# Kernel tuning notes

Measured on AMD Instinct MI355X. Metric: run time of the kernel, lower is better.

Reference implementation:

```python
"""One inference step of a 1-layer hybrid streaming encoder (parallel head groups).

Layer: x += W_out [DiffAttn(h) ; ConformerConv(h)],  h = RMSNorm(x)  (one combined input projection W_in)
       x += relu(RMSNorm(x) W_up)^2 W_down;  final RMSNorm.
Frames are grouped in chunks of CHUNK=64; every mixer is chunk-causal.

Inputs:
  x_prompt   (BATCH, SEQ, D_MODEL)            first SEQ frames of BATCH new streams (positions 0..SEQ-1)
  x_sample   (DEC_BATCH, DEC_SEQ, D_MODEL)    next frames of DEC_BATCH running streams (positions PAST_LEN..)
  cache_k    (DEPTH, DEC_BATCH, PAST_LEN, N_HEADS_A, 2*HEAD_DIM_A)   [k1 | k2] rows of the differential attention
  cache_v    (DEPTH, DEC_BATCH, PAST_LEN, N_HEADS_A, V_DIM_A)
  state_conv (DEPTH, DEC_BATCH, CONV_WIDTH-1, WIDTH_B)               last GLU outputs feeding the depthwise conv
  weights (see setup_inputs)
Returns the tuple
  (y_prompt  (BATCH, SEQ, D_MODEL),
   y_sample  (DEC_BATCH, DEC_SEQ, D_MODEL),
   k_prompt  (DEPTH, BATCH, SEQ, N_HEADS_A, 2*HEAD_DIM_A),
   v_prompt  (DEPTH, BATCH, SEQ, N_HEADS_A, V_DIM_A),
   conv_prompt (DEPTH, BATCH, CONV_WIDTH-1, WIDTH_B),
   k_sample  (DEPTH, DEC_BATCH, DEC_SEQ, N_HEADS_A, 2*HEAD_DIM_A),
   v_sample  (DEPTH, DEC_BATCH, DEC_SEQ, N_HEADS_A, V_DIM_A),
   conv_sample (DEPTH, DEC_BATCH, CONV_WIDTH-1, WIDTH_B))
"""
import math
import jax, jax.numpy as jnp
from jax import lax

D_MODEL = 1024
BATCH = 16
SEQ = 2048
DEPTH = 1
DEC_BATCH = 32
DEC_SEQ = 32
PAST_LEN = 2048

CHUNK = 64
Q_BLOCK = 128
N_HEADS_A = D_MODEL // 256
HEAD_DIM_A = 64
V_DIM_A = 2 * HEAD_DIM_A
QK_WIDTH = N_HEADS_A * 2 * HEAD_DIM_A
WIDTH_A = N_HEADS_A * V_DIM_A
WIDTH_B = D_MODEL - WIDTH_A
A_COLS = 2 * QK_WIDTH + WIDTH_A
IN_COLS = A_COLS + 2 * WIDTH_B
CONV_WIDTH = 31
CONV_PAD = CONV_WIDTH - 1
D_FF = 4 * D_MODEL
N_BUCKETS = 32
MAX_DISTANCE = 128
EPS = 1e-6
NEG_INF = -1e30


def _rms_norm(x, g):
    xf = x.astype(jnp.float32)
    y = xf * lax.rsqrt(jnp.mean(xf * xf, axis=-1, keepdims=True) + EPS)
    return (y * g.astype(jnp.float32)).astype(x.dtype)


def _layer_norm(x, g, b):
    xf = x.astype(jnp.float32)
    mu = jnp.mean(xf, axis=-1, keepdims=True)
    var = jnp.mean(jnp.square(xf - mu), axis=-1, keepdims=True)
    y = (xf - mu) * lax.rsqrt(var + EPS)
    return (y * g.astype(jnp.float32) + b.astype(jnp.float32)).astype(x.dtype)


def _rel_bucket(rel):
    half = N_BUCKETS // 2
    max_exact = half // 2
    n = -rel
    ret = jnp.where(n < 0, half, 0)
    n = jnp.abs(n)
    nf = jnp.maximum(n, 1).astype(jnp.float32)
    large = max_exact + (jnp.log(nf / max_exact) / math.log(MAX_DISTANCE / max_exact)
                         * (half - max_exact)).astype(jnp.int32)
    large = jnp.minimum(large, half - 1)
    return ret + jnp.where(n < max_exact, n, large)


def _diff_attention(q, k, v, past_len, rel_bias, lam, subln_g, lam_init):
    B, T = q.shape[0], q.shape[1]
    n_keys = k.shape[1]
    scale = HEAD_DIM_A ** -0.5
    qh = q.reshape(B, T, N_HEADS_A, 2, HEAD_DIM_A) * scale
    kh = k.reshape(B, n_keys, N_HEADS_A, 2, HEAD_DIM_A)
    outs = []
    for start in range(0, T, Q_BLOCK):
        stop = min(start + Q_BLOCK, T)
        k_end = past_len + stop
        q_pos = past_len + jnp.arange(start, stop)
        k_pos = jnp.arange(k_end)
        bias = rel_bias[_rel_bucket(k_pos[None, :] - q_pos[:, None])]
        bias = jnp.transpose(bias, (2, 0, 1)).astype(jnp.float32)
        mask = (k_pos[None, :] // CHUNK) <= (q_pos[:, None] // CHUNK)
        s = jnp.einsum('bqhmd,bkhmd->bhmqk', qh[:, start:stop], kh[:, :k_end]).astype(jnp.float32)
        s = jnp.where(mask, s + bias[None, :, None], NEG_INF)
        p = jax.nn.softmax(s, axis=-1)
        attn = p[:, :, 0] - lam * p[:, :, 1]
        outs.append(jnp.einsum('bhqk,bkhd->bqhd', attn.astype(v.dtype), v[:, :k_end]))
    o = jnp.concatenate(outs, axis=1)
    o = _rms_norm(o, subln_g) * (1.0 - lam_init)
    return o.reshape(B, T, WIDTH_A)


def _causal_depthwise_conv(u_full, w_dw, b_dw):
    y = lax.conv_general_dilated(u_full, w_dw[:, None, :].astype(u_full.dtype), window_strides=(1,),
                                 padding='VALID', dimension_numbers=('NWC', 'WIO', 'NWC'),
                                 feature_group_count=WIDTH_B)
    return y + b_dw


def _layer(x, past_k, past_v, conv_prefix, rel_bias, lam_init, ln1_g, w_in, lq1, lk1, lq2, lk2,
           subln_g, w_dw, b_dw, cln_g, cln_b, w_out, ln2_g, w_up, w_down):
    B, T, _ = x.shape
    h = _rms_norm(x, ln1_g)
    proj = h @ w_in
    q = proj[..., :QK_WIDTH].reshape(B, T, N_HEADS_A, 2 * HEAD_DIM_A)
    k = proj[..., QK_WIDTH:2 * QK_WIDTH].reshape(B, T, N_HEADS_A, 2 * HEAD_DIM_A)
    v = proj[..., 2 * QK_WIDTH:A_COLS].reshape(B, T, N_HEADS_A, V_DIM_A)
    u = proj[..., A_COLS:A_COLS + WIDTH_B] * jax.nn.sigmoid(proj[..., A_COLS + WIDTH_B:])
    if past_k is None:
        past_len, k_all, v_all = 0, k, v
    else:
        past_len = past_k.shape[1]
        k_all = jnp.concatenate([past_k, k], axis=1)
        v_all = jnp.concatenate([past_v, v], axis=1)
    f32 = jnp.float32
    lam = (jnp.exp(jnp.sum(lq1.astype(f32) * lk1.astype(f32)))
           - jnp.exp(jnp.sum(lq2.astype(f32) * lk2.astype(f32))) + lam_init)
    a = _diff_attention(q, k_all, v_all, past_len, rel_bias, lam, subln_g, lam_init)
    u_full = jnp.concatenate([conv_prefix.astype(u.dtype), u], axis=1)
    c = _layer_norm(_causal_depthwise_conv(u_full, w_dw, b_dw), cln_g, cln_b)
    c = c * jax.nn.sigmoid(c)
    x = x + jnp.concatenate([a, c], axis=-1) @ w_out
    h2 = _rms_norm(x, ln2_g)
    x = x + jnp.square(jax.nn.relu(h2 @ w_up)) @ w_down
    return x, k, v, u_full[:, -CONV_PAD:]


def setup_inputs(seed: int = 0) -> dict:
    key = jax.random.key(seed)
    ks = jax.random.split(key, 24)
    n = jax.random.normal
    f = jnp.float32
    H = N_HEADS_A
    return {
        'x_prompt': n(ks[0], (BATCH, SEQ, D_MODEL), f),
        'x_sample': n(ks[1], (DEC_BATCH, DEC_SEQ, D_MODEL), f),
        'cache_k': n(ks[2], (DEPTH, DEC_BATCH, PAST_LEN, H, 2 * HEAD_DIM_A), f),
        'cache_v': n(ks[3], (DEPTH, DEC_BATCH, PAST_LEN, H, V_DIM_A), f),
        'state_conv': 0.5 * n(ks[4], (DEPTH, DEC_BATCH, CONV_PAD, WIDTH_B), f),
        'rel_bias': 0.5 * n(ks[5], (N_BUCKETS, H), f),
        'ln1_g': 1.0 + 0.05 * n(ks[6], (DEPTH, D_MODEL), f),
        'w_in': n(ks[7], (DEPTH, D_MODEL, IN_COLS), f) * D_MODEL ** -0.5,
        'lambda_q1': 0.1 * n(ks[8], (DEPTH, HEAD_DIM_A), f),
        'lambda_k1': 0.1 * n(ks[9], (DEPTH, HEAD_DIM_A), f),
        'lambda_q2': 0.1 * n(ks[10], (DEPTH, HEAD_DIM_A), f),
        'lambda_k2': 0.1 * n(ks[11], (DEPTH, HEAD_DIM_A), f),
        'subln_g': 1.0 + 0.05 * n(ks[12], (DEPTH, V_DIM_A), f),
        'w_dw': n(ks[13], (DEPTH, CONV_WIDTH, WIDTH_B), f) * CONV_WIDTH ** -0.5,
        'b_dw': 0.02 * n(ks[14], (DEPTH, WIDTH_B), f),
        'conv_ln_g': 1.0 + 0.05 * n(ks[15], (DEPTH, WIDTH_B), f),
        'conv_ln_b': 0.02 * n(ks[16], (DEPTH, WIDTH_B), f),
        'w_out': n(ks[17], (DEPTH, WIDTH_A + WIDTH_B, D_MODEL), f) * (WIDTH_A + WIDTH_B) ** -0.5,
        'ln2_g': 1.0 + 0.05 * n(ks[18], (DEPTH, D_MODEL), f),
        'w_up': n(ks[19], (DEPTH, D_MODEL, D_FF), f) * D_MODEL ** -0.5,
        'w_down': n(ks[20], (DEPTH, D_FF, D_MODEL), f) * D_FF ** -0.5,
        'ln_f_g': 1.0 + 0.05 * n(ks[21], (D_MODEL,), f),
    }


def reference(x_prompt, x_sample, cache_k, cache_v, state_conv, rel_bias, ln1_g, w_in,
              lambda_q1, lambda_k1, lambda_q2, lambda_k2, subln_g, w_dw, b_dw, conv_ln_g,
              conv_ln_b, w_out, ln2_g, w_up, w_down, ln_f_g):
    yp, ys = x_prompt, x_sample
    kp, vp, cp, ksm, vsm, csm = [], [], [], [], [], []
    for l in range(DEPTH):
        lam_init = 0.8 - 0.6 * math.exp(-0.3 * l)
        wts = (ln1_g[l], w_in[l], lambda_q1[l], lambda_k1[l], lambda_q2[l], lambda_k2[l],
               subln_g[l], w_dw[l], b_dw[l], conv_ln_g[l], conv_ln_b[l], w_out[l], ln2_g[l],
               w_up[l], w_down[l])
        zero_prefix = jnp.zeros((yp.shape[0], CONV_PAD, WIDTH_B), yp.dtype)
        yp, k1, v1, c1 = _layer(yp, None, None, zero_prefix, rel_bias, lam_init, *wts)
        ys, k2, v2, c2 = _layer(ys, cache_k[l], cache_v[l], state_conv[l], rel_bias, lam_init, *wts)
        kp.append(k1); vp.append(v1); cp.append(c1)
        ksm.append(k2); vsm.append(v2); csm.append(c2)
    yp = _rms_norm(yp, ln_f_g)
    ys = _rms_norm(ys, ln_f_g)
    return (yp, ys, jnp.stack(kp), jnp.stack(vp), jnp.stack(cp), jnp.stack(ksm), jnp.stack(vsm), jnp.stack(csm))
```

## Files before the change

kernel.hip:

```cpp
#include <hip/hip_runtime.h>
#include <hip/hip_bf16.h>
#include <cstdio>
#include <cstdint>
#include <cmath>
namespace pg8 {
#define PG8_LAS __attribute__((address_space(3)))
typedef unsigned short bf16_t;
typedef short bf16x8 __attribute__((ext_vector_type(8)));
typedef float f32x4 __attribute__((ext_vector_type(4)));
typedef unsigned u32x4 __attribute__((ext_vector_type(4)));
constexpr int BM = 256, BK = 64, HALF = 128, HTB = HALF * BK * 2  , STAGE_BYTES = 8 * HTB, NXCD = 8, WGM = 8;

__host__ __device__ __forceinline__ int lds_byte(int r, int c) { const int st = (r >> 4) * 2 + (c >> 5), rr = r & 15, cc = c & 31, ob = rr * 64 + cc * 2; return st * 1024 + (ob ^ (((ob >> 9) & 1) << 5)); }
__host__ __device__ __forceinline__ void stage_rc(int b, int& R, int& C) { const int st = b / 1024, sb = b % 1024, swz = sb ^ (((sb >> 9) & 1) << 5); R = (st >> 1) * 16 + swz / 64; C = (st & 1) * 32 + (swz % 64) / 2; }
__host__ __device__ __forceinline__ int perm32(int rho) { const int n = rho >> 4, i = rho & 15; return 8 * (i >> 2) + 4 * n + (i & 3); }

struct Unit { int pm, pn; };
struct Gemm { const bf16_t* A; const bf16_t* Bt; int M, N, K; };

struct StaticOrder {
    int nM, nN, nwg, G, c;
    __host__ __device__ void init(int M, int N, int G_, int c_) { nM = M / BM; nN = N / BM; nwg = nM * nN; G = G_; c = c_; }
    __host__ __device__ bool next(int i, Unit& u) const {
        const long L = (long)i * G + c; if (L >= nwg) return false;
        int wgid = (int)L; { const int q = nwg / NXCD, r = nwg % NXCD, xcd = wgid % NXCD, off = wgid / NXCD; wgid = (xcd < r ? xcd * (q + 1) : r * (q + 1) + (xcd - r) * q) + off; }
        const int nig = WGM * nN, gid = wgid / nig, fm = gid * WGM, gsz = (nM - fm) < WGM ? (nM - fm) : WGM;
        u.pm = fm + ((wgid % nig) % gsz); u.pn = (wgid % nig) / gsz; return true;
    }
    __device__ __forceinline__ void a_ready(const Unit&) const {}
    __device__ __forceinline__ void done(const Unit&) const {}
};


__device__ __forceinline__ unsigned cvt_pk_bf16(float lo, float hi) { unsigned r; asm volatile("v_cvt_pk_bf16_f32 %0, %1, %2" : "=v"(r) : "v"(lo), "v"(hi)); return r; }
__device__ __forceinline__ u32x4 pack8(const f32x4 v0, const f32x4 v1) { u32x4 w; w.x = cvt_pk_bf16(v0[0], v0[1]); w.y = cvt_pk_bf16(v0[2], v0[3]); w.z = cvt_pk_bf16(v1[0], v1[1]); w.w = cvt_pk_bf16(v1[2], v1[3]); return w; }
__device__ __forceinline__ float sigmoidf_fast(float g) { return __builtin_amdgcn_rcpf(1.0f + __builtin_amdgcn_exp2f(-1.4426950408889634f * g)); }

constexpr int PROMPT_ROWS = 32768;
constexpr int KC_ROWS = 2112;

struct EpiProj {
    static constexpr bool PERM = true, AFTER_DRAIN = false;
    bf16_t *Q, *Kp, *Vp, *Kc, *Vc, *U; float *okp, *ovp, *oks, *ovs; float qscale;
    __device__ __forceinline__ void operator()(const f32x4 (&acc)[2][2][4][2], const Unit& u, int wr, int wc, int fr, int fq) const {
        const int pn = u.pn; const bool sample = u.pm >= PROMPT_ROWS / BM;
        const int row0 = u.pm * BM + wr * 64 + fr, cl = wc * 32 + 8 * fq;
        if (pn < 2) {
#pragma unroll
            for (int ai = 0; ai < 2; ++ai)
#pragma unroll
                for (int m = 0; m < 4; ++m) { bf16_t* rp = Q + (size_t)(row0 + ai * HALF + m * 16) * 512 + pn * 256 + cl;
#pragma unroll
                    for (int bj = 0; bj < 2; ++bj) *(u32x4*)(rp + bj * HALF) = pack8(acc[ai][bj][m][0] * qscale, acc[ai][bj][m][1] * qscale); }
        } else if (pn < 6) {
            const bool isV = pn >= 4; const int c0 = (pn & 1) * 256 + cl;
#pragma unroll
            for (int ai = 0; ai < 2; ++ai)
#pragma unroll
                for (int m = 0; m < 4; ++m) { const int R = row0 + ai * HALF + m * 16;
                    if (!sample) { bf16_t* bp = (isV ? Vp : Kp) + (size_t)R * 512 + c0; float* fp = (isV ? ovp : okp) + (size_t)R * 512 + c0;
#pragma unroll
                        for (int bj = 0; bj < 2; ++bj) { const f32x4 v0 = acc[ai][bj][m][0], v1 = acc[ai][bj][m][1];
                            *(u32x4*)(bp + bj * HALF) = pack8(v0, v1); *(f32x4*)(fp + bj * HALF) = v0; *(f32x4*)(fp + bj * HALF + 4) = v1; } }
                    else { float* fp = (isV ? ovs : oks) + (size_t)(R - PROMPT_ROWS) * 512 + c0;
#pragma unroll
                        for (int bj = 0; bj < 2; ++bj) { *(f32x4*)(fp + bj * HALF) = acc[ai][bj][m][0]; *(f32x4*)(fp + bj * HALF + 4) = acc[ai][bj][m][1]; } } }
        } else {
            const int c0 = (pn - 6) * 128 + cl;
#pragma unroll
            for (int ai = 0; ai < 2; ++ai)
#pragma unroll
                for (int m = 0; m < 4; ++m) { const int R = row0 + ai * HALF + m * 16; f32x4 o0, o1;
#pragma unroll
                    for (int i = 0; i < 4; ++i) { o0[i] = acc[ai][0][m][0][i] * sigmoidf_fast(acc[ai][1][m][0][i]); o1[i] = acc[ai][0][m][1][i] * sigmoidf_fast(acc[ai][1][m][1][i]); }
                    *(u32x4*)(U + (size_t)R * 512 + c0) = pack8(o0, o1); }
        }
    }
};
struct EpiRes1 {
    static constexpr bool PERM = true, AFTER_DRAIN = false;
    const float* resP; const float* resS; bf16_t* XB; float* ssq;
    __device__ __forceinline__ void operator()(const f32x4 (&acc)[2][2][4][2], const Unit& u, int wr, int wc, int fr, int fq) const {
        const int row0 = u.pm * BM + wr * 64 + fr, col0 = u.pn * BM + wc * 32 + 8 * fq;
        const float* rbase = (u.pm >= PROMPT_ROWS / BM) ? resS - (size_t)PROMPT_ROWS * 1024 : resP;
#pragma unroll
        for (int ai = 0; ai < 2; ++ai)
#pragma unroll
            for (int m = 0; m < 4; ++m) { const int R = row0 + ai * HALF + m * 16; const size_t off = (size_t)R * 1024 + col0; float q = 0.f;
#pragma unroll
                for (int bj = 0; bj < 2; ++bj) { const f32x4 r0 = *(const f32x4*)(rbase + off + bj * HALF), r1 = *(const f32x4*)(rbase + off + bj * HALF + 4);
                    const f32x4 v0 = r0 + acc[ai][bj][m][0], v1 = r1 + acc[ai][bj][m][1];
                    q += (v0[0] * v0[0] + v0[1] * v0[1]) + (v0[2] * v0[2] + v0[3] * v0[3]) + (v1[0] * v1[0] + v1[1] * v1[1]) + (v1[2] * v1[2] + v1[3] * v1[3]);
                    *(u32x4*)(XB + off + bj * HALF) = pack8(v0, v1); }
                q += __shfl_xor(q, 16); q += __shfl_xor(q, 32);
                if (fq == 0) ssq[(size_t)R * 16 + u.pn * 4 + wc] = q; }
    }
};
struct EpiRelu2 {
    static constexpr bool PERM = true, AFTER_DRAIN = false;
    bf16_t* O; int ldc; const float* ssq; float eps;
    __device__ __forceinline__ void operator()(const f32x4 (&acc)[2][2][4][2], const Unit& u, int wr, int wc, int fr, int fq) const {
        const int row0 = u.pm * BM + wr * 64 + fr, col0 = u.pn * BM + wc * 32 + 8 * fq;
#pragma unroll
        for (int ai = 0; ai < 2; ++ai)
#pragma unroll
            for (int m = 0; m < 4; ++m) { const int R = row0 + ai * HALF + m * 16; const f32x4* sp = (const f32x4*)(ssq + (size_t)R * 16);
                const f32x4 s0 = sp[0], s1 = sp[1], s2 = sp[2], s3 = sp[3]; const f32x4 st = (s0 + s1) + (s2 + s3);
                const float rstd = 1.0f / sqrtf(((st[0] + st[1]) + (st[2] + st[3])) * (1.0f / 1024.0f) + eps);
                bf16_t* rp = O + (size_t)R * ldc + col0;
#pragma unroll
                for (int bj = 0; bj < 2; ++bj) { f32x4 v0 = acc[ai][bj][m][0], v1 = acc[ai][bj][m][1];
#pragma unroll
                    for (int i = 0; i < 4; ++i) { const float a = fmaxf(v0[i], 0.f) * rstd, b = fmaxf(v1[i], 0.f) * rstd; v0[i] = a * a; v1[i] = b * b; }
                    *(u32x4*)(rp + bj * HALF) = pack8(v0, v1); } }
    }
};
struct EpiRes2 {
    static constexpr bool PERM = true, AFTER_DRAIN = false;
    const bf16_t* XB; float* out;
    __device__ __forceinline__ void operator()(const f32x4 (&acc)[2][2][4][2], const Unit& u, int wr, int wc, int fr, int fq) const {
        const int row0 = u.pm * BM + wr * 64 + fr, col0 = u.pn * BM + wc * 32 + 8 * fq;
#pragma unroll
        for (int ai = 0; ai < 2; ++ai)
#pragma unroll
            for (int m = 0; m < 4; ++m) { const size_t off = (size_t)(row0 + ai * HALF + m * 16) * 1024 + col0;
#pragma unroll
                for (int bj = 0; bj < 2; ++bj) { const u32x4 w = *(const u32x4*)(XB + off + bj * HALF); f32x4 r0, r1;
                    r0[0] = __builtin_bit_cast(float, w.x << 16); r0[1] = __builtin_bit_cast(float, w.x & 0xffff0000u); r0[2] = __builtin_bit_cast(float, w.y << 16); r0[3] = __builtin_bit_cast(float, w.y & 0xffff0000u);
                    r1[0] = __builtin_bit_cast(float, w.z << 16); r1[1] = __builtin_bit_cast(float, w.z & 0xffff0000u); r1[2] = __builtin_bit_cast(float, w.w << 16); r1[3] = __builtin_bit_cast(float, w.w & 0xffff0000u);
                    *(f32x4*)(out + off + bj * HALF) = r0 + acc[ai][bj][m][0]; *(f32x4*)(out + off + bj * HALF + 4) = r1 + acc[ai][bj][m][1]; } }
    }
};

template <class Epi, class Sched, bool ALIGN_EPI = false, bool SP2 = false>
__device__ __forceinline__ void gemm_phase(PG8_LAS unsigned char* lds, const Gemm g, const Sched& S, const Epi& E) {
    const int tid = threadIdx.x, wid = __builtin_amdgcn_readfirstlane(tid >> 6), lane = tid & 63, wr = wid >> 2, wc = wid & 3, fr = lane & 15, fq = lane >> 4;
    const int K = g.K, nt = K / BK;
    unsigned voffA[2], voffB[2];
#pragma unroll
    for (int i = 0; i < 2; ++i) { int R, C; stage_rc(tid * 16 + i * 8192, R, C); const int Rb = Epi::PERM ? ((R & ~31) + perm32(R & 31)) : R;
        voffA[i] = (unsigned)(R * K + C) * 2u; voffB[i] = (unsigned)(Rb * K + C) * 2u; }
    const size_t kstep = (size_t)(BK * 2);
    const size_t hstep = (size_t)HALF * K * 2;
    const size_t tstep = 2 * hstep;
    const unsigned ldsw = (unsigned)wid * 1024u;
    const int aoff = lds_byte(wr * 64 + fr, fq * 8), boff = lds_byte(wc * 32 + fr, fq * 8);
#define PG8_SA(b, h) (((b) * 2 + (h)) * HTB)
#define PG8_SB(b, h) ((4 + (b) * 2 + (h)) * HTB)
#define PG8_STAGE(bufoff, gbase, voff) do { _Pragma("unroll") for (int _i = 0; _i < 2; ++_i) \
        __builtin_amdgcn_global_load_lds((const unsigned*)((const char*)(gbase) + (voff)[_i]), (PG8_LAS unsigned*)(lds + (bufoff) + ldsw + _i * 8192), 16, 0, 0); } while (0)
#define PG8_LDA(dst, b, h) do { _Pragma("unroll") for (int m = 0; m < 4; ++m) _Pragma("unroll") for (int k = 0; k < 2; ++k) dst[m][k] = *(const PG8_LAS bf16x8*)(lds + PG8_SA(b, h) + aoff + m * 2048 + k * 1024); } while (0)
#define PG8_LDB(dst, b, h) do { _Pragma("unroll") for (int n = 0; n < 2; ++n) _Pragma("unroll") for (int k = 0; k < 2; ++k) dst[n][k] = *(const PG8_LAS bf16x8*)(lds + PG8_SB(b, h) + boff + n * 2048 + k * 1024); } while (0)
#define PG8_MMA(ai, bj, At, Bt) do { __builtin_amdgcn_s_setprio(1); _Pragma("unroll") for (int m = 0; m < 4; ++m) _Pragma("unroll") for (int n = 0; n < 2; ++n) _Pragma("unroll") for (int k = 0; k < 2; ++k) \
        acc[ai][bj][m][n] = __builtin_amdgcn_mfma_f32_16x16x32_bf16(Bt[n][k], At[m][k], acc[ai][bj][m][n], 0, 0, 0); __builtin_amdgcn_s_setprio(0); } while (0)
#define PG8_WAIT_V(n) asm volatile("s_waitcnt vmcnt(" #n ")" ::: "memory")
#define PG8_WAIT_L(n) asm volatile("s_waitcnt lgkmcnt(" #n ")" ::: "memory")
#define PG8_BAR __builtin_amdgcn_s_barrier()
#define PG8_SCHED __builtin_amdgcn_sched_barrier(0)
    Unit cur, nxt; int ui = 0;
    if (!S.next(0, cur)) return;
    f32x4 acc[2][2][4][2];
#pragma unroll
    for (int a = 0; a < 2; ++a)
#pragma unroll
        for (int b = 0; b < 2; ++b)
#pragma unroll
            for (int m = 0; m < 4; ++m)
#pragma unroll
                for (int n = 0; n < 2; ++n) acc[a][b][m][n] = (f32x4){0.f, 0.f, 0.f, 0.f};
    bf16x8 At[4][2], B0[2][2], B1[2][2];
    const char* cA = (const char*)g.A + (size_t)cur.pm * tstep; const char* cB = (const char*)g.Bt + (size_t)cur.pn * tstep;
    S.a_ready(cur);
    if constexpr (SP2) {
        PG8_STAGE(PG8_SB(0, 0), cB, voffB); PG8_STAGE(PG8_SB(0, 1), cB + hstep, voffB); PG8_STAGE(PG8_SA(0, 0), cA, voffA); PG8_STAGE(PG8_SA(0, 1), cA + hstep, voffA);
        if (wr == 1) PG8_BAR;
        PG8_WAIT_V(2); PG8_BAR;
        PG8_STAGE(PG8_SB(1, 0), cB + kstep, voffB); PG8_STAGE(PG8_SA(1, 0), cA + kstep, voffA); PG8_STAGE(PG8_SB(1, 1), cB + hstep + kstep, voffB);
        PG8_WAIT_V(6); PG8_BAR;
    } else {
        PG8_STAGE(PG8_SB(0, 0), cB, voffB); PG8_STAGE(PG8_SA(0, 0), cA, voffA); PG8_STAGE(PG8_SB(0, 1), cB + hstep, voffB); PG8_STAGE(PG8_SA(0, 1), cA + hstep, voffA);
        if (wr == 1) PG8_BAR;
        PG8_WAIT_V(4); PG8_BAR;
        PG8_STAGE(PG8_SB(1, 0), cB + kstep, voffB); PG8_STAGE(PG8_SA(1, 0), cA + kstep, voffA); PG8_STAGE(PG8_SB(1, 1), cB + hstep + kstep, voffB);
        PG8_WAIT_V(6); PG8_BAR;
    }
    for (;;) {
        const bool has_next = S.next(ui + 1, nxt);
        const char* nA = has_next ? (const char*)g.A + (size_t)nxt.pm * tstep : cA; const char* nB = has_next ? (const char*)g.Bt + (size_t)nxt.pn * tstep : cB;
        for (int t = 0; t < nt; t += 2) {
            const bool last = (t == nt - 2);
            const char* a1 = cA + (size_t)(t + 1) * kstep;
            const char* a2 = last ? nA : cA + (size_t)(t + 2) * kstep; const char* b2 = last ? nB : cB + (size_t)(t + 2) * kstep;
            const char* a3 = a2 + kstep; const char* b3 = b2 + kstep;
            if (last && has_next) S.a_ready(nxt);
            if constexpr (SP2) {
            PG8_LDB(B0, 0, 0); PG8_LDB(B1, 0, 1); PG8_SCHED; PG8_LDA(At, 0, 0); PG8_STAGE(PG8_SA(1, 1), a1 + hstep, voffA);
            PG8_WAIT_V(8); PG8_WAIT_L(0); PG8_BAR; PG8_MMA(0, 0, At, B0); PG8_MMA(0, 1, At, B1); PG8_BAR; PG8_SCHED;
            PG8_LDA(At, 0, 1); PG8_STAGE(PG8_SB(0, 0), b2, voffB); PG8_STAGE(PG8_SB(0, 1), b2 + hstep, voffB); PG8_STAGE(PG8_SA(0, 0), a2, voffA);
            PG8_WAIT_V(8); PG8_WAIT_L(0); PG8_BAR; PG8_MMA(1, 0, At, B0); PG8_MMA(1, 1, At, B1); PG8_BAR; PG8_SCHED;
            PG8_LDB(B0, 1, 0); PG8_LDB(B1, 1, 1); PG8_SCHED; PG8_LDA(At, 1, 0); PG8_STAGE(PG8_SA(0, 1), a2 + hstep, voffA);
            PG8_WAIT_V(8); PG8_WAIT_L(0); PG8_BAR; PG8_MMA(0, 0, At, B0); PG8_MMA(0, 1, At, B1); PG8_BAR; PG8_SCHED;
            PG8_LDA(At, 1, 1); PG8_STAGE(PG8_SB(1, 0), b3, voffB); PG8_STAGE(PG8_SB(1, 1), b3 + hstep, voffB); PG8_STAGE(PG8_SA(1, 0), a3, voffA);
            PG8_WAIT_V(8); PG8_WAIT_L(0); PG8_BAR; PG8_MMA(1, 0, At, B0); PG8_MMA(1, 1, At, B1); PG8_BAR; PG8_SCHED;
            } else {
            PG8_LDB(B0, 0, 0); PG8_SCHED; PG8_LDA(At, 0, 0); PG8_STAGE(PG8_SA(1, 1), a1 + hstep, voffA);
            PG8_WAIT_L(8); PG8_BAR; PG8_WAIT_L(0); PG8_MMA(0, 0, At, B0); PG8_BAR; PG8_SCHED;
            PG8_LDB(B1, 0, 1); PG8_STAGE(PG8_SB(0, 0), b2, voffB);
            PG8_BAR; PG8_WAIT_L(0); PG8_MMA(0, 1, At, B1); PG8_BAR;
            PG8_LDA(At, 0, 1); PG8_STAGE(PG8_SA(0, 0), a2, voffA);
            PG8_BAR; PG8_WAIT_L(0); PG8_MMA(1, 0, At, B0); PG8_BAR; PG8_SCHED;
            PG8_STAGE(PG8_SB(0, 1), b2 + hstep, voffB);
            PG8_WAIT_V(6); PG8_BAR; PG8_MMA(1, 1, At, B1); PG8_BAR;
            PG8_LDB(B0, 1, 0); PG8_SCHED; PG8_LDA(At, 1, 0); PG8_STAGE(PG8_SA(0, 1), a2 + hstep, voffA);
            PG8_WAIT_L(8); PG8_BAR; PG8_WAIT_L(0); PG8_MMA(0, 0, At, B0); PG8_BAR; PG8_SCHED;
            PG8_LDB(B1, 1, 1); PG8_STAGE(PG8_SB(1, 0), b3, voffB);
            PG8_BAR; PG8_WAIT_L(0); PG8_MMA(0, 1, At, B1); PG8_BAR;
            PG8_LDA(At, 1, 1); PG8_STAGE(PG8_SA(1, 0), a3, voffA);
            PG8_BAR; PG8_WAIT_L(0); PG8_MMA(1, 0, At, B0); PG8_BAR; PG8_SCHED;
            PG8_STAGE(PG8_SB(1, 1), b3 + hstep, voffB);
            PG8_WAIT_V(6); PG8_BAR; PG8_MMA(1, 1, At, B1); PG8_BAR;
            }
        }
        if constexpr (ALIGN_EPI) { if (wr == 0) PG8_BAR; }
        if constexpr (!Epi::AFTER_DRAIN) { E(acc, cur, wr, wc, fr, fq); S.done(cur); }
        if (!has_next) break;
#pragma unroll
        for (int a = 0; a < 2; ++a)
#pragma unroll
            for (int b = 0; b < 2; ++b)
#pragma unroll
                for (int m = 0; m < 4; ++m)
#pragma unroll
                    for (int n = 0; n < 2; ++n) acc[a][b][m][n] = (f32x4){0.f, 0.f, 0.f, 0.f};
        cur = nxt; cA = nA; cB = nB; ++ui;
        if constexpr (ALIGN_EPI) { if (wr == 1) PG8_BAR; }
    }
    PG8_WAIT_V(0);
    if constexpr (!ALIGN_EPI) { if (wr == 0) PG8_BAR; }
    PG8_BAR;
    if constexpr (Epi::AFTER_DRAIN) { E.fused(acc, cur, wr, wc, fr, fq, lds, wid, lane); S.done(cur); }
#undef PG8_SA
#undef PG8_SB
#undef PG8_STAGE
#undef PG8_LDA
#undef PG8_LDB
#undef PG8_MMA
#undef PG8_WAIT_V
#undef PG8_WAIT_L
#undef PG8_BAR
#undef PG8_SCHED
}
}

constexpr int DM = 1024, NSEQ_P = 16, TP = 2048, NSEQ_S = 32, TS = 32, PAST = 2048;
constexpr int MROWS = NSEQ_P * TP + NSEQ_S * TS;
constexpr int NH = 4, INCOLS = 2560, DFF = 4096, CW = 31, CPAD = 30, WB = 512;
constexpr float EPS = 1e-6f, LAM_INIT = 0.2f;
constexpr float LOG2E = 1.4426950408889634f;
constexpr size_t O_YP = 0, O_YS = (size_t)NSEQ_P * TP * DM, O_KP = O_YS + (size_t)NSEQ_S * TS * DM, O_VP = O_KP + (size_t)NSEQ_P * TP * 512,
                 O_CP = O_VP + (size_t)NSEQ_P * TP * 512, O_KS = O_CP + (size_t)NSEQ_P * CPAD * WB, O_VS = O_KS + (size_t)NSEQ_S * TS * 512,
                 O_CS = O_VS + (size_t)NSEQ_S * TS * 512, O_END = O_CS + (size_t)NSEQ_S * CPAD * WB;
static_assert(O_END == 69943296, "output size");
constexpr size_t MiB = 1u << 20;
constexpr size_t WS_CTL = 0, CTL_ZERO_BYTES = 1 * MiB;
constexpr size_t WS_SSQ = 1 * MiB + 512 * 1024;
constexpr size_t WS_WIN = 4 * MiB, WS_WOUT = 9 * MiB, WS_WUP = 11 * MiB, WS_WDN = 19 * MiB;
constexpr size_t WS_XN = 27 * MiB;
constexpr size_t WS_H = 93 * MiB;
constexpr size_t WS_Q = 93 * MiB, WS_KP = 126 * MiB, WS_VP = 158 * MiB, WS_KC = 190 * MiB, WS_VC = 256 * MiB, WS_U = 322 * MiB, WS_AC = 355 * MiB, WS_END = 421 * MiB;
static_assert(WS_SSQ + (size_t)MROWS * 16 * 4 <= WS_WIN && WS_WDN + (size_t)DM * DFF * 2 <= WS_XN && WS_XN + (size_t)MROWS * DM * 2 <= WS_H && WS_H + (size_t)MROWS * DFF * 2 <= WS_END && WS_KC + (size_t)NSEQ_S * pg8::KC_ROWS * 512 * 2 <= WS_VC && WS_VC + (size_t)NSEQ_S * pg8::KC_ROWS * 512 * 2 <= WS_U && WS_U + (size_t)MROWS * 512 * 2 <= WS_AC && WS_AC + (size_t)MROWS * DM * 2 <= WS_END, "ws map");
constexpr int CW_TMO = 0, CW_CODE = 1, CW_BAR = 4096;

constexpr int RING_OFF = 0, RING_BYTES = 131072;
constexpr int LDSCTL_OFF = RING_BYTES, MISC_OFF = LDSCTL_OFF + 320;
constexpr int LDS_BYTES = 147456;
constexpr int NWAVES = 8;

#define GAS __attribute__((address_space(1)))
#define LAS __attribute__((address_space(3)))
typedef unsigned short bf16;
typedef unsigned v4u __attribute__((ext_vector_type(4)));
typedef float f32x4 __attribute__((ext_vector_type(4)));
typedef float f32x16 __attribute__((ext_vector_type(16)));
typedef short bf16x8 __attribute__((ext_vector_type(8)));
typedef short s16x4 __attribute__((ext_vector_type(4)));
typedef GAS unsigned gu32;
#define RLX_AGENT __ATOMIC_RELAXED, __HIP_MEMORY_SCOPE_AGENT
#define LDS_WAIT() asm volatile("s_waitcnt lgkmcnt(0)" ::: "memory")
#define VM_WAIT() asm volatile("s_waitcnt vmcnt(0)" ::: "memory")
__device__ __forceinline__ unsigned f2bf(float f) { unsigned u = __builtin_bit_cast(unsigned, f); return (u + 0x7fffu + ((u >> 16) & 1u)) >> 16; }
__device__ __forceinline__ unsigned pk2(float lo, float hi) { return f2bf(lo) | (f2bf(hi) << 16); }
__device__ __forceinline__ float bf2f(unsigned short h) { return __builtin_bit_cast(float, (unsigned)h << 16); }

__device__ __forceinline__ float dpp_row_sum(float v) {
    v += __builtin_bit_cast(float, __builtin_amdgcn_update_dpp(0, __builtin_bit_cast(int, v), 0xB1, 0xF, 0xF, true));
    v += __builtin_bit_cast(float, __builtin_amdgcn_update_dpp(0, __builtin_bit_cast(int, v), 0x4E, 0xF, 0xF, true));
    v += __builtin_bit_cast(float, __builtin_amdgcn_update_dpp(0, __builtin_bit_cast(int, v), 0x141, 0xF, 0xF, true));
    v += __builtin_bit_cast(float, __builtin_amdgcn_update_dpp(0, __builtin_bit_cast(int, v), 0x140, 0xF, 0xF, true));
    return v;
}
__device__ __forceinline__ float dpp_wave_sum63(float v) {
    v = dpp_row_sum(v);
    v += __builtin_bit_cast(float, __builtin_amdgcn_update_dpp(0, __builtin_bit_cast(int, v), 0x142, 0xA, 0xF, false));
    v += __builtin_bit_cast(float, __builtin_amdgcn_update_dpp(0, __builtin_bit_cast(int, v), 0x143, 0xC, 0xF, false));
    return v;
}

namespace att {
constexpr int SLOTK = 16384, SLOTV = 16384;
constexpr int L_K = 0, L_V = 2 * SLOTK;
constexpr int L_TAB = RING_BYTES + 1024, L_WS = L_TAB + 4 * 192 * 4, L_ML = L_WS + 2048, L_END = L_ML + 2048;
static_assert(L_V + 2 * SLOTV <= RING_BYTES && L_END <= LDS_BYTES && L_TAB >= MISC_OFF + 128, "attention LDS");
__device__ __forceinline__ int crow(int r, int hi) { return (r & 3) + 8 * (r >> 2) + 4 * hi; }
typedef float f32x2_t __attribute__((ext_vector_type(2))); typedef __bf16 bf16x2_t __attribute__((ext_vector_type(2)));
__device__ __forceinline__ unsigned cvtpk_s(float lo, float hi) { f32x2_t v = {lo, hi}; bf16x2_t b = __builtin_convertvector(v, bf16x2_t); return __builtin_bit_cast(unsigned, b); }
typedef short v4i16_t __attribute__((ext_vector_type(4)));
__device__ __forceinline__ s16x4 vtr(const LAS unsigned char* p) { return __builtin_bit_cast(s16x4, __builtin_amdgcn_ds_read_tr16_b64_v4i16((LAS v4i16_t*)p)); }
__device__ __forceinline__ void glds(const bf16* g, LAS unsigned char* l) { __builtin_amdgcn_global_load_lds((const unsigned*)g, (LAS unsigned*)l, 16, 0, 0); }
__device__ __forceinline__ int t5_bucket(int delta) {
    int n = -delta, ret = 0; if (n < 0) { ret = 16; n = -n; }
    const int v = n < 8 ? n : (n < 12 ? 8 : n < 16 ? 9 : n < 23 ? 10 : n < 32 ? 11 : n < 46 ? 12 : n < 64 ? 13 : n < 91 ? 14 : 15);
    return ret + v;
}
struct AUnit { const bf16* Q; const bf16* K; const bf16* V; bf16* O; int h, NT, nkeys, qpos0, nrb; };

__device__ __forceinline__ void attn_unit(const AUnit& u, LAS unsigned char* lds, float lam, const float* __restrict__ subg) {
    const int tid = threadIdx.x, lane = tid & 63, r32 = lane & 31, hi = lane >> 5;
    const int wid = __builtin_amdgcn_readfirstlane(tid >> 6), mp = wid & 1, rb = wid >> 1;
    const bool active = rb < u.nrb;
    const int qbase = u.qpos0 + 32 * rb, chunk = qbase >> 6;
    LAS float* wsf = (LAS float*)(lds + L_WS) + wid * 64;
    const LAS float* tab = (const LAS float*)(lds + L_TAB) + u.h * 192;
    const bf16* ksrc = u.K + (size_t)lane * 512 + u.h * 128 + wid * 8;
    const bf16* vsrc = u.V + (size_t)(16 * (wid & 3) + (lane >> 2)) * 512 + u.h * 128 + (wid >> 2) * 32 + (lane & 3) * 8;
#define ATT_DMA(t, slot) do { const size_t go_ = (size_t)(t) * 64 * 512; \
        glds(ksrc + go_, lds + L_K + (slot) * SLOTK + wid * 1024); glds(ksrc + go_ + 64, lds + L_K + (slot) * SLOTK + 8192 + wid * 1024); \
        glds(vsrc + go_, lds + L_V + (slot) * SLOTV + wid * 1024); glds(vsrc + go_ + 64, lds + L_V + (slot) * SLOTV + 8192 + wid * 1024); } while (0)
    bf16x8 qr[4];
#pragma unroll
    for (int d0 = 0; d0 < 4; ++d0) qr[d0] = active ? *(const bf16x8*)(u.Q + (size_t)(32 * rb + r32) * 512 + u.h * 128 + mp * 64 + d0 * 16 + hi * 8) : (bf16x8){0, 0, 0, 0, 0, 0, 0, 0};
    float m = -1e30f, l = 0.f; f32x16 o[4];
#pragma unroll
    for (int d = 0; d < 4; ++d) o[d] = f32x16{};
    ATT_DMA(0, 0);
    for (int t = 0; t < u.NT; ++t) {
        asm volatile("s_waitcnt vmcnt(0) lgkmcnt(0)\n\ts_barrier" ::: "memory");
        if (t + 1 < u.NT) ATT_DMA(t + 1, (t + 1) & 1);
        if (active && t <= chunk) {
            const int slot = t & 1;
            const LAS unsigned char* kb = lds + L_K + slot * SLOTK + mp * 8192 + hi * 1024 + r32 * 16;
            f32x16 p0 = f32x16{}, p1 = f32x16{};
#pragma unroll
            for (int d0 = 0; d0 < 4; ++d0) { const bf16x8 b0 = *(const LAS bf16x8*)(kb + d0 * 2048), b1 = *(const LAS bf16x8*)(kb + d0 * 2048 + 512);
                p0 = __builtin_amdgcn_mfma_f32_32x32x16_bf16(b0, qr[d0], p0, 0, 0, 0); p1 = __builtin_amdgcn_mfma_f32_32x32x16_bf16(b1, qr[d0], p1, 0, 0, 0); }
            const int kq = 64 * t - qbase;
            if (kq + 63 <= -128) { const float c = tab[0];
#pragma unroll
                for (int r = 0; r < 16; ++r) { p0[r] += c; p1[r] += c; } }
            else { const int dl = kq - r32 + 128;
#pragma unroll
                for (int r = 0; r < 16; ++r) { const int j = dl + crow(r, hi); const int i0 = min(max(j, 0), 191), i1 = min(max(j + 32, 0), 191); p0[r] += tab[i0]; p1[r] += tab[i1]; } }
            if (64 * t + 64 > u.nkeys) {
#pragma unroll
                for (int r = 0; r < 16; ++r) { const int j = 64 * t + crow(r, hi); if (j >= u.nkeys) p0[r] = -1e30f; if (j + 32 >= u.nkeys) p1[r] = -1e30f; } }
            float rm = fmaxf(p0[0], p1[0]);
#pragma unroll
            for (int r = 1; r < 16; ++r) rm = fmaxf(rm, fmaxf(p0[r], p1[r]));
            { auto rr = __builtin_amdgcn_permlane32_swap(__float_as_uint(rm), __float_as_uint(rm), false, false); rm = fmaxf(__uint_as_float(rr[0]), __uint_as_float(rr[1])); }
            const float mn = fmaxf(m, rm), alpha = __builtin_amdgcn_exp2f(m - mn); m = mn;
            float rs = 0.f;
#pragma unroll
            for (int r = 0; r < 16; ++r) { p0[r] = __builtin_amdgcn_exp2f(p0[r] - mn); p1[r] = __builtin_amdgcn_exp2f(p1[r] - mn); rs += p0[r] + p1[r]; }
            l = l * alpha + rs;
            if (__builtin_amdgcn_ballot_w64(alpha != 1.0f) != 0ull) {
                if (hi == 0) wsf[r32] = alpha;
#pragma unroll
                for (int r = 0; r < 16; ++r) { const float a = wsf[crow(r, hi)];
#pragma unroll
                    for (int d = 0; d < 4; ++d) o[d][r] *= a; }
            }
            v4u pw[4];
#pragma unroll
            for (int i = 0; i < 4; ++i) { pw[0][i] = cvtpk_s(p0[2 * i], p0[2 * i + 1]); pw[1][i] = cvtpk_s(p0[8 + 2 * i], p0[9 + 2 * i]); pw[2][i] = cvtpk_s(p1[2 * i], p1[2 * i + 1]); pw[3][i] = cvtpk_s(p1[8 + 2 * i], p1[9 + 2 * i]); }
            const LAS unsigned char* vp = lds + L_V + slot * SLOTV + ((lane >> 4) & 1) * 32 + (lane & 3) * 8 + (4 * hi + ((lane & 15) >> 2)) * 64;
#pragma unroll
            for (int d = 0; d < 4; ++d)
#pragma unroll
                for (int ks = 0; ks < 4; ++ks) { const s16x4 lo = vtr(vp + d * 4096 + ks * 1024), h4 = vtr(vp + d * 4096 + ks * 1024 + 512);
                    const bf16x8 vf = (bf16x8){lo[0], lo[1], lo[2], lo[3], h4[0], h4[1], h4[2], h4[3]};
                    o[d] = __builtin_amdgcn_mfma_f32_32x32x16_bf16(__builtin_bit_cast(bf16x8, pw[ks]), vf, o[d], 0, 0, 0); }
        }
    }
#undef ATT_DMA
    __syncthreads();
    { auto rr = __builtin_amdgcn_permlane32_swap(__float_as_uint(l), __float_as_uint(l), false, false); l = __uint_as_float(rr[0]) + __uint_as_float(rr[1]); }
    if (active) {
        if (hi == 0) wsf[r32] = 1.0f / l;
#pragma unroll
        for (int r = 0; r < 16; ++r) { const float a = wsf[crow(r, hi)];
#pragma unroll
            for (int d = 0; d < 4; ++d) o[d][r] *= a; }
        if (mp == 1) { LAS float* X = (LAS float*)lds + rb * 4096;
#pragma unroll
            for (int d = 0; d < 4; ++d)
#pragma unroll
                for (int r = 0; r < 16; ++r) X[(d * 16 + r) * 64 + lane] = o[d][r]; }
    }
    __syncthreads();
    if (active && mp == 0) {
        const LAS float* X = (const LAS float*)lds + rb * 4096;
        float ss[16];
#pragma unroll
        for (int r = 0; r < 16; ++r) ss[r] = 0.f;
#pragma unroll
        for (int d = 0; d < 4; ++d)
#pragma unroll
            for (int r = 0; r < 16; ++r) { const float a = o[d][r] - lam * X[(d * 16 + r) * 64 + lane]; o[d][r] = a; ss[r] += a * a; }
#pragma unroll
        for (int off = 1; off < 32; off <<= 1)
#pragma unroll
            for (int r = 0; r < 16; ++r) ss[r] += __shfl_xor(ss[r], off);
        float g[4];
#pragma unroll
        for (int d = 0; d < 4; ++d) g[d] = subg[32 * d + r32] * (1.0f - LAM_INIT);
#pragma unroll
        for (int r = 0; r < 16; ++r) { const float rstd = 1.0f / sqrtf(ss[r] * (1.0f / 128.0f) + EPS); bf16* op = u.O + (size_t)(32 * rb + crow(r, hi)) * 1024 + u.h * 128 + r32;
#pragma unroll
            for (int d = 0; d < 4; ++d) op[32 * d] = (bf16)f2bf(o[d][r] * rstd * g[d]); }
    }
    __syncthreads();
}
}

namespace atts {
using att::crow; using att::cvtpk_s; using att::vtr; typedef unsigned u32x2_t __attribute__((ext_vector_type(2)));
constexpr int NTILE = 65, NIT = 17;
struct SUnit { const float* Kc; const float* Vc; const float* Kn; const float* Vn; const bf16* Q; bf16* O; int h; };
__device__ __forceinline__ void sattn_unit(const SUnit& u, LAS unsigned char* lds, float lam, const float* __restrict__ subg) {
    const int tid = threadIdx.x, lane = tid & 63, r32 = lane & 31, hi = lane >> 5;
    const int wid = __builtin_amdgcn_readfirstlane(tid >> 6), mp = wid & 1, kvq = wid >> 1;
    LAS float* wsf = (LAS float*)(lds + att::L_WS) + wid * 64;
    const LAS float* tab = (const LAS float*)(lds + att::L_TAB) + u.h * 192;
    LAS unsigned char* vslot = lds + kvq * 16384;
    bf16x8 qr[4];
#pragma unroll
    for (int d0 = 0; d0 < 4; ++d0) qr[d0] = *(const bf16x8*)(u.Q + (size_t)r32 * 512 + u.h * 128 + mp * 64 + d0 * 16 + hi * 8);
    const int koff = r32 * 512 + u.h * 128 + mp * 64 + 8 * hi;
    const int voff = (lane >> 4) * 512 + u.h * 128 + 64 * mp + 4 * (lane & 15);
    const int vwoff = (2 * mp + ((lane & 15) >> 3)) * 2048 + (lane >> 4) * 64 + (lane & 7) * 8;
    const int vroff = ((lane >> 4) & 1) * 32 + (lane & 3) * 8 + (4 * hi + ((lane & 15) >> 2)) * 64;
    const int nt = (kvq == 3) ? 17 : 16;
    f32x4 kf[8], vf[8]; bf16x8 kb[4];
#define ATS_ROWS(T, KP, VP) const float* KP = ((T) < 64) ? u.Kc + (size_t)(T) * 32 * 512 : u.Kn; const float* VP = ((T) < 64) ? u.Vc + (size_t)(T) * 32 * 512 : u.Vn
#define ATS_LOAD(T) do { ATS_ROWS(T, kp_, vp_); _Pragma("unroll") for (int d0 = 0; d0 < 4; ++d0) { kf[2 * d0] = *(const f32x4*)(kp_ + koff + 16 * d0); kf[2 * d0 + 1] = *(const f32x4*)(kp_ + koff + 16 * d0 + 4); } \
        _Pragma("unroll") for (int e = 0; e < 8; ++e) vf[e] = *(const f32x4*)(vp_ + voff + e * 4 * 512); } while (0)
#define ATS_CVT(slot) do { _Pragma("unroll") for (int d0 = 0; d0 < 4; ++d0) { v4u w; w.x = cvtpk_s(kf[2 * d0][0], kf[2 * d0][1]); w.y = cvtpk_s(kf[2 * d0][2], kf[2 * d0][3]); w.z = cvtpk_s(kf[2 * d0 + 1][0], kf[2 * d0 + 1][1]); w.w = cvtpk_s(kf[2 * d0 + 1][2], kf[2 * d0 + 1][3]); kb[d0] = __builtin_bit_cast(bf16x8, w); } \
        _Pragma("unroll") for (int e = 0; e < 8; ++e) { u32x2_t w; w.x = cvtpk_s(vf[e][0], vf[e][1]); w.y = cvtpk_s(vf[e][2], vf[e][3]); *(LAS u32x2_t*)(vslot + (slot) * 8192 + vwoff + e * 256) = w; } } while (0)
    float m = -1e30f, l = 0.f; f32x16 o[4];
#pragma unroll
    for (int d = 0; d < 4; ++d) o[d] = f32x16{};
    ATS_LOAD(16 * kvq); ATS_CVT(0);
    __syncthreads();
    for (int i = 0; i < NIT; ++i) {
        const bool have = i < nt, havenext = i + 1 < nt;
        if (havenext) ATS_LOAD(16 * kvq + i + 1);
        if (have) {
            const int slot = i & 1, k0 = 32 * (16 * kvq + i);
            f32x16 p = f32x16{};
#pragma unroll
            for (int d0 = 0; d0 < 4; ++d0) p = __builtin_amdgcn_mfma_f32_32x32x16_bf16(kb[d0], qr[d0], p, 0, 0, 0);
            const int kq = k0 - PAST;
            if (kq + 31 <= -128) { const float c = tab[0];
#pragma unroll
                for (int r = 0; r < 16; ++r) p[r] += c; }
            else { const int dl = kq - r32 + 128;
#pragma unroll
                for (int r = 0; r < 16; ++r) { const int j = dl + crow(r, hi); p[r] += tab[min(max(j, 0), 191)]; } }
            float rm = p[0];
#pragma unroll
            for (int r = 1; r < 16; ++r) rm = fmaxf(rm, p[r]);
            { auto rr = __builtin_amdgcn_permlane32_swap(__float_as_uint(rm), __float_as_uint(rm), false, false); rm = fmaxf(__uint_as_float(rr[0]), __uint_as_float(rr[1])); }
            const float mn = fmaxf(m, rm), alpha = __builtin_amdgcn_exp2f(m - mn); m = mn;
            float rs = 0.f;
#pragma unroll
            for (int r = 0; r < 16; ++r) { p[r] = __builtin_amdgcn_exp2f(p[r] - mn); rs += p[r]; }
            l = l * alpha + rs;
            if (__builtin_amdgcn_ballot_w64(alpha != 1.0f) != 0ull) {
                if (hi == 0) wsf[r32] = alpha;
#pragma unroll
                for (int r = 0; r < 16; ++r) { const float a = wsf[crow(r, hi)];
#pragma unroll
                    for (int d = 0; d < 4; ++d) o[d][r] *= a; }
            }
            v4u pw[2];
#pragma unroll
            for (int q = 0; q < 4; ++q) { pw[0][q] = cvtpk_s(p[2 * q], p[2 * q + 1]); pw[1][q] = cvtpk_s(p[8 + 2 * q], p[9 + 2 * q]); }
            const LAS unsigned char* vp = vslot + slot * 8192 + vroff;
#pragma unroll
            for (int d = 0; d < 4; ++d)
#pragma unroll
                for (int ks = 0; ks < 2; ++ks) { const s16x4 lo = vtr(vp + d * 2048 + ks * 1024), h4 = vtr(vp + d * 2048 + ks * 1024 + 512);
                    const bf16x8 vv = (bf16x8){lo[0], lo[1], lo[2], lo[3], h4[0], h4[1], h4[2], h4[3]};
                    o[d] = __builtin_amdgcn_mfma_f32_32x32x16_bf16(__builtin_bit_cast(bf16x8, pw[ks]), vv, o[d], 0, 0, 0); }
        }
        if (havenext) ATS_CVT((i + 1) & 1);
        __syncthreads();
    }
#undef ATS_ROWS
#undef ATS_LOAD
#undef ATS_CVT
    { auto rr = __builtin_amdgcn_permlane32_swap(__float_as_uint(l), __float_as_uint(l), false, false); l = __uint_as_float(rr[0]) + __uint_as_float(rr[1]); }
    { LAS float* X = (LAS float*)lds + wid * 4096;
#pragma unroll
        for (int d = 0; d < 4; ++d)
#pragma unroll
            for (int r = 0; r < 16; ++r) X[(d * 16 + r) * 64 + lane] = o[d][r];
        LAS float* ML = (LAS float*)(lds + att::L_ML) + wid * 64;
        if (hi == 0) { ML[2 * r32] = m; ML[2 * r32 + 1] = l; } }
    __syncthreads();
    {
        const int q = 4 * wid + (lane >> 4), g = lane & 15, d0 = 8 * g;
        const int qhi = (q >> 2) & 1, qr_ = (q & 3) + 4 * (q >> 3);
        const int eoff = ((d0 >> 5) * 16 + qr_) * 64 + (d0 & 31) + 32 * qhi;
        float a[2][8];
#pragma unroll
        for (int mm = 0; mm < 2; ++mm) {
            float mw[4], lw[4], M = -1e30f;
#pragma unroll
            for (int k = 0; k < 4; ++k) { const LAS float* ML = (const LAS float*)(lds + att::L_ML) + (2 * k + mm) * 64; mw[k] = ML[2 * q]; lw[k] = ML[2 * q + 1]; M = fmaxf(M, mw[k]); }
            float L = 0.f, sc[4];
#pragma unroll
            for (int k = 0; k < 4; ++k) { sc[k] = __builtin_amdgcn_exp2f(mw[k] - M); L += sc[k] * lw[k]; }
            const float inv = 1.0f / L;
#pragma unroll
            for (int j = 0; j < 8; ++j) { float acc = 0.f;
#pragma unroll
                for (int k = 0; k < 4; ++k) acc += sc[k] * ((const LAS float*)lds)[(2 * k + mm) * 4096 + eoff + j];
                a[mm][j] = acc * inv; }
        }
        float ss = 0.f, v[8];
#pragma unroll
        for (int j = 0; j < 8; ++j) { v[j] = a[0][j] - lam * a[1][j]; ss += v[j] * v[j]; }
        ss = dpp_row_sum(ss);
        const float rstd = 1.0f / sqrtf(ss * (1.0f / 128.0f) + EPS) * (1.0f - LAM_INIT);
        const f32x4 g0 = *(const f32x4*)(subg + d0), g1 = *(const f32x4*)(subg + d0 + 4);
        v4u w; w.x = cvtpk_s(v[0] * rstd * g0[0], v[1] * rstd * g0[1]); w.y = cvtpk_s(v[2] * rstd * g0[2], v[3] * rstd * g0[3]); w.z = cvtpk_s(v[4] * rstd * g1[0], v[5] * rstd * g1[1]); w.w = cvtpk_s(v[6] * rstd * g1[2], v[7] * rstd * g1[3]);
        *(v4u*)(u.O + (size_t)q * 1024 + u.h * 128 + d0) = w;
    }
    __syncthreads();
}
}
#define XB_TMO      128
#define XB_XCNT(j)  (256  + 64 * (j))
#define XB_XSUB(j)  (1280 + 64 * (j))
#define XB_XGEN(j)  (2304 + 64 * (j))
#define XB_TOP      3328
#define XB_TOPGEN   3392
#define XCD_BAR_WORDS 3456
#define XB_SPIN_CAP (1u << 18)

__device__ __forceinline__ unsigned xb_ld(unsigned* p)              { return __hip_atomic_load(p, __ATOMIC_RELAXED, __HIP_MEMORY_SCOPE_AGENT); }
__device__ __forceinline__ unsigned xb_add(unsigned* p, unsigned v) { return __hip_atomic_fetch_add(p, v, __ATOMIC_RELAXED, __HIP_MEMORY_SCOPE_AGENT); }
__device__ __forceinline__ unsigned xb_xcc_id() { return (unsigned)__builtin_amdgcn_s_getreg((3 << 11) | 20) & 0xFu; }
#define XB_SPIN(cond, bar) do { unsigned _sp = 0; while (cond) { __builtin_amdgcn_s_sleep(1); \
    if ((++_sp & 255u) == 0u) { if (xb_ld(&(bar)[XB_TMO])) break; if (_sp > XB_SPIN_CAP) { atomicAdd(&(bar)[XB_TMO], 1u); break; } } } } while (0)

struct XcdBarrier {
    unsigned* bar; unsigned x;
    volatile LAS unsigned* st;
};

__device__ __forceinline__ XcdBarrier xcd_barrier_post(unsigned* bar, volatile LAS unsigned* st) {
    XcdBarrier b; b.bar = bar; b.x = xb_xcc_id(); b.st = st;
    if (threadIdx.x == 0) (void)xb_add(&bar[XB_XCNT(b.x)], 1u);
    return b;
}
__device__ __forceinline__ void xcd_barrier_complete(unsigned* bar, unsigned x, unsigned& nloc, unsigned& nx) {
    const unsigned G = gridDim.x * gridDim.y * gridDim.z;
    unsigned sum, cnt, mine, sp = 0u;
    for (;;) {
        sum = 0u; cnt = 0u; mine = 0u;
#pragma unroll
        for (unsigned j = 0; j < 16; ++j) { const unsigned c = xb_ld(&bar[XB_XCNT(j)]); sum += c; cnt += (c > 0u) ? 1u : 0u; mine = (j == x) ? c : mine; }
        if (sum == G) break;
        __builtin_amdgcn_s_sleep(1);
        if ((++sp & 255u) == 0u) { if (xb_ld(&bar[XB_TMO])) break; if (sp > XB_SPIN_CAP) { atomicAdd(&bar[XB_TMO], 1u); break; } }
    }
    nloc = mine > 0u ? mine : 1u; nx = cnt > 0u ? cnt : 1u;
}

__device__ __forceinline__ void xcd_barrier(const XcdBarrier& b) {
    asm volatile("s_waitcnt vmcnt(0)" ::: "memory");
    __syncthreads();
    if (threadIdx.x == 0) {
        unsigned* bar = b.bar;
        __builtin_amdgcn_s_waitcnt(0);
        unsigned nloc = b.st[0], nx = b.st[1];
        if (nloc == 0u) { xcd_barrier_complete(bar, b.x, nloc, nx); b.st[0] = nloc; b.st[1] = nx; }
        const unsigned old = xb_add(&bar[XB_XSUB(b.x)], 1u);
        const unsigned gen = old / nloc;
        if (old + 1u == (gen + 1u) * nloc) {
            __builtin_amdgcn_fence(__ATOMIC_RELEASE, "agent");
            asm volatile("s_waitcnt vmcnt(0)" ::: "memory");
            const unsigned og = xb_add(&bar[XB_TOP], 1u);
            const unsigned tg = og / nx;
            if (og + 1u == (tg + 1u) * nx) xb_add(&bar[XB_TOPGEN], 1u);
            else XB_SPIN(xb_ld(&bar[XB_TOPGEN]) == tg, bar);
            __builtin_amdgcn_fence(__ATOMIC_ACQUIRE, "agent");
            xb_add(&bar[XB_XGEN(b.x)], 1u);
            asm volatile("s_waitcnt vmcnt(0)" ::: "memory");
        } else {
            XB_SPIN(xb_ld(&bar[XB_XGEN(b.x)]) == gen, bar);
            __builtin_amdgcn_fence(__ATOMIC_ACQUIRE, "agent");
            asm volatile("s_waitcnt vmcnt(0)" ::: "memory");
        }
    }
    __syncthreads();
}

struct Frame {
    LAS unsigned char* lds;
    volatile LAS unsigned* MISC;
    gu32* ctl;
    int tid, lane, wave;
    int vcu, G;
    const float *xp, *xs, *cache_k, *cache_v, *state_conv, *rel_bias, *ln1_g, *w_in, *lq1, *lk1, *lq2, *lk2, *subln_g, *w_dw, *b_dw, *cln_g, *cln_b, *w_out, *ln2_g, *w_up, *w_down, *lnf_g;
    float* out;
    bf16 *Win_t, *Wout_t, *Wup_t, *Wdn_t, *XN, *Q, *Kp, *Vp, *Kc, *Vc, *U, *AC, *H; float* ssq;
};
__device__ __forceinline__ float wave_sum(float v) {
#pragma unroll
    for (int o = 1; o < 64; o <<= 1) v += __shfl_xor(v, o);
    return v;
}
__device__ __forceinline__ void p0_transpose_item(const float* W, int K, int N, bf16* WT, LAS float* scr, int k0, int n0, int sn0, int lane, const float* kgain = nullptr) {
#pragma unroll 8
    for (int i = 0; i < 32; ++i) { const int kk = 2 * i + (lane >> 5); const float gk = kgain ? kgain[k0 + kk] : 1.0f; scr[kk * 33 + (lane & 31)] = W[(size_t)(k0 + kk) * N + sn0 + (lane & 31)] * gk; }
    LDS_WAIT(); asm volatile("" ::: "memory");
    const int c = lane & 7;
#pragma unroll
    for (int j = 0; j < 4; ++j) { const int n = (lane >> 3) + 8 * j; const LAS float* s = scr + (8 * c) * 33 + n;
        v4u o; o.x = pk2(s[0 * 33], s[1 * 33]); o.y = pk2(s[2 * 33], s[3 * 33]); o.z = pk2(s[4 * 33], s[5 * 33]); o.w = pk2(s[6 * 33], s[7 * 33]);
        *(GAS v4u*)(WT + (size_t)(n0 + n) * K + k0 + 8 * c) = o; }
    LDS_WAIT(); asm volatile("" ::: "memory");
}
__device__ __forceinline__ int win_src_col(int n0) {
    if (n0 < 1536) return n0;
    const int j = n0 - 1536, t = j >> 8, jj = j & 255;
    return jj < 128 ? 1536 + 128 * t + jj : 2048 + 128 * t + (jj - 128);
}
template <bool BF> __device__ __forceinline__ void rms_row(const float* xrow, const float* g, void* orow, int lane) {
    const GAS f32x4* xr = (const GAS f32x4*)xrow + lane; const GAS f32x4* gr = (const GAS f32x4*)g + lane;
    f32x4 v[4]; float s = 0.f;
#pragma unroll
    for (int j = 0; j < 4; ++j) { v[j] = xr[64 * j]; s += (v[j].x * v[j].x + v[j].y * v[j].y) + (v[j].z * v[j].z + v[j].w * v[j].w); }
    const float rstd = 1.0f / sqrtf(wave_sum(s) * (1.0f / 1024.0f) + EPS);
#pragma unroll
    for (int j = 0; j < 4; ++j) { const f32x4 gg = gr[64 * j]; const f32x4 y = v[j] * rstd * gg;
        if (BF) ((GAS unsigned long long*)orow)[lane + 64 * j] = (unsigned long long)pk2(y.x, y.y) | ((unsigned long long)pk2(y.z, y.w) << 32);
        else ((GAS f32x4*)orow)[lane + 64 * j] = y; }
}
__device__ __forceinline__ const float* x_row(const Frame& F, int R) { return R < pg8::PROMPT_ROWS ? F.xp + (size_t)R * DM : F.xs + (size_t)(R - pg8::PROMPT_ROWS) * DM; }

__device__ __forceinline__ void p0_prologue(Frame& F) {
    LAS float* scr = (LAS float*)(F.lds + RING_OFF + F.wave * 16384);
    const int gw = F.vcu * NWAVES + F.wave, NGW = F.G * NWAVES;
    constexpr int I_IN = (DM / 64) * (INCOLS / 32), I_OUT = (DM / 64) * (DM / 32), I_UP = (DM / 64) * (DFF / 32), I_DN = (DFF / 64) * (DM / 32);
    constexpr int NITEMS = I_IN + I_OUT + I_UP + I_DN;
    for (int it = gw; it < NITEMS; it += NGW) {
        int r = it;
        if (r < I_IN) { const int nb = INCOLS / 32, kb = r / nb, n0 = 32 * (r % nb); p0_transpose_item(F.w_in, DM, INCOLS, F.Win_t, scr, 64 * kb, n0, win_src_col(n0), F.lane); continue; } r -= I_IN;
        if (r < I_OUT) { const int nb = DM / 32, kb = r / nb, n0 = 32 * (r % nb); p0_transpose_item(F.w_out, DM, DM, F.Wout_t, scr, 64 * kb, n0, n0, F.lane); continue; } r -= I_OUT;
        if (r < I_UP) { const int nb = DFF / 32, kb = r / nb, n0 = 32 * (r % nb); p0_transpose_item(F.w_up, DM, DFF, F.Wup_t, scr, 64 * kb, n0, n0, F.lane, F.ln2_g); continue; } r -= I_UP;
        { const int nb = DM / 32, kb = r / nb, n0 = 32 * (r % nb); p0_transpose_item(F.w_down, DFF, DM, F.Wdn_t, scr, 64 * kb, n0, n0, F.lane); }
    }
    for (int R = gw; R < MROWS; R += NGW) rms_row<true>(x_row(F, R), F.ln1_g, F.XN + (size_t)R * DM, F.lane);
}

__device__ __forceinline__ void attn_phase(Frame& F) {
    LAS float* tab = (LAS float*)(F.lds + att::L_TAB);
    for (int i = F.tid; i < 4 * 192; i += NWAVES * 64) { const int h = i / 192, d = i % 192 - 128; tab[i] = F.rel_bias[att::t5_bucket(d) * NH + h] * LOG2E; }
    float s1 = 0.f, s2 = 0.f;
    for (int i = 0; i < 64; ++i) { s1 += F.lq1[i] * F.lk1[i]; s2 += F.lq2[i] * F.lk2[i]; }
    const float lam = expf(s1) - expf(s2) + LAM_INIT;
    __syncthreads();
    for (int pg = F.vcu; pg < 256; pg += F.G) {
        const int bh = pg >> 2, s = pg & 3, b = bh >> 2, h = bh & 3;
        for (int i = 0; i < 4; ++i) { const int qb = (i == 0) ? 15 - s : (i == 1) ? 8 + s : (i == 2) ? 7 - s : s;
            att::AUnit u; u.Q = F.Q + (size_t)(b * TP + 128 * qb) * 512; u.K = F.Kp + (size_t)b * TP * 512; u.V = F.Vp + (size_t)b * TP * 512; u.O = F.AC + (size_t)(b * TP + 128 * qb) * 1024;
            u.h = h; u.NT = 2 * qb + 2; u.nkeys = 64 * u.NT; u.qpos0 = 128 * qb; u.nrb = 4;
            att::attn_unit(u, F.lds, lam, F.subln_g); }
    }
    for (int su = F.vcu; su < NSEQ_S * NH; su += F.G) {
        const int b = su >> 2, h = su & 3;
        atts::SUnit u; u.Kc = F.cache_k + (size_t)b * PAST * 512; u.Vc = F.cache_v + (size_t)b * PAST * 512; u.Kn = F.out + O_KS + (size_t)b * TS * 512; u.Vn = F.out + O_VS + (size_t)b * TS * 512;
        u.Q = F.Q + (size_t)(pg8::PROMPT_ROWS + b * TS) * 512; u.O = F.AC + (size_t)(pg8::PROMPT_ROWS + b * TS) * 1024; u.h = h;
        atts::sattn_unit(u, F.lds, lam, F.subln_g);
    }
}

template <int NPRE, bool HP> __device__ __forceinline__ void conv_load(float (&u0)[38], float (&u1)[38], const bf16* up, const float* pp) {
#pragma unroll
    for (int i = 0; i < 38; ++i) {
        if (i >= NPRE) { const unsigned v = *(const unsigned*)(up + (size_t)i * WB); u0[i] = __builtin_bit_cast(float, v << 16); u1[i] = __builtin_bit_cast(float, v & 0xffff0000u); }
        else if (HP) { const float2 v = *(const float2*)(pp + (size_t)i * WB); u0[i] = v.x; u1[i] = v.y; }
        else { u0[i] = 0.f; u1[i] = 0.f; } }
}
__device__ __forceinline__ void conv_phase(Frame& F) {
    LAS float* red = (LAS float*)(F.lds + 96 * 1024);
    LAS float* stat = red + 128;
    const int cp = F.tid & 255, rh = F.wave >> 2, c = 2 * cp;
    float w0[CW], w1[CW];
#pragma unroll
    for (int j = 0; j < CW; ++j) { const float2 ww = *(const float2*)(F.w_dw + j * WB + c); w0[j] = ww.x; w1[j] = ww.y; }
    const float2 bdw = *(const float2*)(F.b_dw + c), lg = *(const float2*)(F.cln_g + c), lb = *(const float2*)(F.cln_b + c);
    constexpr int NU_P = NSEQ_P * (TP / 16), NU_S = NSEQ_S * (TS / 16);
    for (int un = F.vcu; un < NU_P + NU_S; un += F.G) {
        int b, t0, T, rowbase; const float* pre = nullptr; float* ost;
        if (un < NU_P) { b = un / (TP / 16); t0 = (un % (TP / 16)) * 16; T = TP; rowbase = b * TP; ost = F.out + O_CP + (size_t)b * CPAD * WB; }
        else { const int s = un - NU_P; b = s >> 1; t0 = (s & 1) * 16; T = TS; rowbase = pg8::PROMPT_ROWS + b * TS; pre = F.state_conv + (size_t)b * CPAD * WB; ost = F.out + O_CS + (size_t)b * CPAD * WB; }
        const int tb = t0 + 8 * rh;
        float u0[38], u1[38];
        { const int npre = tb >= CPAD ? 0 : CPAD - tb;
            const bf16* up = F.U + (size_t)(rowbase + tb - CPAD) * WB + c; const float* pp = pre ? pre + (size_t)tb * WB + c : nullptr;
            if (npre == 0) conv_load<0, false>(u0, u1, up, pp);
            else if (pre) { if (npre == 30) conv_load<30, true>(u0, u1, up, pp); else if (npre == 22) conv_load<22, true>(u0, u1, up, pp); else if (npre == 14) conv_load<14, true>(u0, u1, up, pp); else conv_load<6, true>(u0, u1, up, pp); }
            else { if (npre == 30) conv_load<30, false>(u0, u1, up, pp); else if (npre == 22) conv_load<22, false>(u0, u1, up, pp); else if (npre == 14) conv_load<14, false>(u0, u1, up, pp); else conv_load<6, false>(u0, u1, up, pp); } }
        float y0[8], y1[8];
#pragma unroll
        for (int i = 0; i < 8; ++i) { float a0 = bdw.x, a1 = bdw.y;
#pragma unroll
            for (int j = 0; j < CW; ++j) { a0 += w0[j] * u0[i + j]; a1 += w1[j] * u1[i + j]; }
            y0[i] = a0; y1[i] = a1; }
#pragma unroll
        for (int i = 0; i < 8; ++i) { const float s1 = dpp_wave_sum63(y0[i] + y1[i]), s2 = dpp_wave_sum63(y0[i] * y0[i] + y1[i] * y1[i]);
            if (F.lane == 63) { red[F.wave * 16 + 2 * i] = s1; red[F.wave * 16 + 2 * i + 1] = s2; } }
        __syncthreads();
        if (F.tid < 16) { const int r = F.tid, h = r >> 3, i = r & 7; float a = 0.f, q = 0.f;
#pragma unroll
            for (int ww = 0; ww < 4; ++ww) { a += red[(4 * h + ww) * 16 + 2 * i]; q += red[(4 * h + ww) * 16 + 2 * i + 1]; }
            const float mean = a * (1.0f / WB), var = fmaxf(q * (1.0f / WB) - mean * mean, 0.f);
            stat[2 * r] = mean; stat[2 * r + 1] = 1.0f / sqrtf(var + EPS); }
        __syncthreads();
#pragma unroll
        for (int i = 0; i < 8; ++i) { const float mean = stat[2 * (8 * rh + i)], rstd = stat[2 * (8 * rh + i) + 1];
            float v0 = (y0[i] - mean) * rstd * lg.x + lb.x, v1 = (y1[i] - mean) * rstd * lg.y + lb.y; v0 = v0 * pg8::sigmoidf_fast(v0); v1 = v1 * pg8::sigmoidf_fast(v1);
            *(unsigned*)(F.AC + (size_t)(rowbase + tb + i) * 1024 + 512 + c) = pk2(v0, v1);
            const int t = tb + i; if (t >= T - CPAD) *(float2*)(ost + (size_t)(t - (T - CPAD)) * WB + c) = make_float2(u0[CPAD + i], u1[CPAD + i]); }
        __syncthreads();
    }
}

#ifndef MK_N_LAUNCHES
#define MK_N_LAUNCHES 1
#endif
constexpr int N_PHASES = 8;
constexpr int N_LAUNCHES = MK_N_LAUNCHES;
struct Args { const float* in[22]; float* out; unsigned char* ws; int ph_lo, ph_hi, li, pad; };
__global__ void __launch_bounds__(NWAVES * 64, 2) fwd_kernel(Args args) {
    extern __shared__ __attribute__((aligned(16))) unsigned char lds[];
    Frame F;
    F.lds = (LAS unsigned char*)lds;
    F.MISC = (volatile LAS unsigned*)(F.lds + MISC_OFF);
    F.tid = threadIdx.x; F.lane = F.tid & 63; F.wave = __builtin_amdgcn_readfirstlane(F.tid >> 6);
    F.G = gridDim.x; { const int bx = blockIdx.x; F.vcu = (F.G % 8 == 0) ? (bx % 8) * (F.G / 8) + bx / 8 : bx; }
    unsigned char* ws = args.ws;
    F.ctl = (gu32*)(ws + WS_CTL);
    F.xp = args.in[0]; F.xs = args.in[1]; F.cache_k = args.in[2]; F.cache_v = args.in[3]; F.state_conv = args.in[4]; F.rel_bias = args.in[5]; F.ln1_g = args.in[6]; F.w_in = args.in[7];
    F.lq1 = args.in[8]; F.lk1 = args.in[9]; F.lq2 = args.in[10]; F.lk2 = args.in[11]; F.subln_g = args.in[12]; F.w_dw = args.in[13]; F.b_dw = args.in[14]; F.cln_g = args.in[15]; F.cln_b = args.in[16];
    F.w_out = args.in[17]; F.ln2_g = args.in[18]; F.w_up = args.in[19]; F.w_down = args.in[20]; F.lnf_g = args.in[21]; F.out = args.out;
    F.Win_t = (bf16*)(ws + WS_WIN); F.Wout_t = (bf16*)(ws + WS_WOUT); F.Wup_t = (bf16*)(ws + WS_WUP); F.Wdn_t = (bf16*)(ws + WS_WDN); F.XN = (bf16*)(ws + WS_XN);
    F.Q = (bf16*)(ws + WS_Q); F.Kp = (bf16*)(ws + WS_KP); F.Vp = (bf16*)(ws + WS_VP); F.Kc = (bf16*)(ws + WS_KC); F.Vc = (bf16*)(ws + WS_VC); F.U = (bf16*)(ws + WS_U); F.AC = (bf16*)(ws + WS_AC); F.H = (bf16*)(ws + WS_H); F.ssq = (float*)(ws + WS_SSQ);
    for (int u = F.tid; u < (LDS_BYTES - LDSCTL_OFF) / 4; u += NWAVES * 64) ((LAS unsigned*)(F.lds + LDSCTL_OFF))[u] = 0u;
    __syncthreads();
    XcdBarrier bar; bar.bar = (unsigned*)(F.ctl + CW_BAR); bar.x = 0; bar.st = nullptr;
    if (N_LAUNCHES == 1) bar = xcd_barrier_post((unsigned*)(F.ctl + CW_BAR), F.MISC + 8);
    const int lo = args.ph_lo, hi = args.ph_hi;
#define IN(k) (lo <= (k) && (k) < hi)
#define SEAM(k) do { if (IN(k) && IN((k) + 1)) xcd_barrier(bar); } while (0)
#ifndef REP_PHASE
#define REP_PHASE -1
#endif
#ifndef REP_N
#define REP_N 1
#endif
#define NREP(k) (((k) == REP_PHASE) ? 1 + REP_N : 1)
    const float QSCALE = 0.125f * LOG2E;

    if (IN(0)) for (int rep = 0; rep < NREP(0); ++rep) { p0_prologue(F); SEAM(0); }
    if (IN(1)) for (int rep = 0; rep < NREP(1); ++rep) {
        pg8::Gemm g{F.XN, F.Win_t, MROWS, INCOLS, DM}; pg8::StaticOrder S; S.init(MROWS, INCOLS, F.G, (int)blockIdx.x);
        pg8::EpiProj E{F.Q, F.Kp, F.Vp, F.Kc, F.Vc, F.U, F.out + O_KP, F.out + O_VP, F.out + O_KS, F.out + O_VS, QSCALE};
        pg8::gemm_phase<pg8::EpiProj, pg8::StaticOrder, true, true>(F.lds + RING_OFF, g, S, E);
        SEAM(1);
    }
    if (IN(2)) { for (int rep = 0; rep < NREP(2); ++rep) attn_phase(F); for (int rep = 0; rep < NREP(8); ++rep) conv_phase(F); SEAM(2); }
    if (IN(3)) for (int rep = 0; rep < NREP(3); ++rep) {
        pg8::Gemm g{F.AC, F.Wout_t, MROWS, DM, DM}; pg8::StaticOrder S; S.init(MROWS, DM, F.G, (int)blockIdx.x);
        pg8::EpiRes1 E{F.xp, F.xs, F.XN, F.ssq};
        pg8::gemm_phase<pg8::EpiRes1, pg8::StaticOrder, true, true>(F.lds + RING_OFF, g, S, E);
        SEAM(3);
    }
    if (IN(5)) for (int rep = 0; rep < NREP(5); ++rep) {
        pg8::Gemm g{F.XN, F.Wup_t, MROWS, DFF, DM}; pg8::StaticOrder S; S.init(MROWS, DFF, F.G, (int)blockIdx.x);
        pg8::EpiRelu2 E{F.H, DFF, F.ssq, EPS};
        pg8::gemm_phase<pg8::EpiRelu2, pg8::StaticOrder, true, true>(F.lds + RING_OFF, g, S, E);
        SEAM(5);
    }
    if (IN(6)) {
        pg8::Gemm g{F.H, F.Wdn_t, MROWS, DM, DFF}; pg8::StaticOrder S; S.init(MROWS, DM, F.G, (int)blockIdx.x);
        pg8::EpiRes2 E{F.XN, F.out};
        pg8::gemm_phase<pg8::EpiRes2, pg8::StaticOrder, true, true>(F.lds + RING_OFF, g, S, E);
        SEAM(6);
    }
    if (IN(7)) {
        const int gw = F.vcu * NWAVES + F.wave, NGW = F.G * NWAVES;
        for (int R = gw; R < MROWS; R += NGW) rms_row<false>(F.out + (size_t)R * DM, F.lnf_g, F.out + (size_t)R * DM, F.lane);
    }
#undef IN
#undef SEAM
}

extern "C" void kernel_launch(void* const* d_in, const int* in_sizes, int n_in, void* d_out, int out_size, void* d_ws, size_t ws_size, hipStream_t stream) {
    static int grid = 0;
    if (grid == 0) {
        if (n_in != 22 || (size_t)out_size != O_END || ws_size < WS_END) { fprintf(stderr, "kernel_launch: unexpected shapes: n_in %d out %d ws %zu; nothing launched\n", n_in, out_size, ws_size); grid = -1; return; }
        int dev = 0, cus = 0, per_cu = 0;
        if (hipGetDevice(&dev) != hipSuccess || hipDeviceGetAttribute(&cus, hipDeviceAttributeMultiprocessorCount, dev) != hipSuccess) { fprintf(stderr, "kernel_launch: device query failed\n"); grid = -1; return; }
        if (hipFuncSetAttribute((const void*)fwd_kernel, hipFuncAttributeMaxDynamicSharedMemorySize, LDS_BYTES) != hipSuccess) { fprintf(stderr, "kernel_launch: hipFuncSetAttribute failed\n"); grid = -1; return; }
        if (hipOccupancyMaxActiveBlocksPerMultiprocessor(&per_cu, (const void*)fwd_kernel, NWAVES * 64, LDS_BYTES) != hipSuccess || per_cu < 1) { fprintf(stderr, "kernel_launch: occupancy query reports %d blocks per CU\n", per_cu); }
        (void)hipGetLastError();
        grid = cus;
    }
    if (grid < 0) return;
    (void)hipMemsetAsync((char*)d_ws + WS_CTL, 0, CTL_ZERO_BYTES, stream);
    Args a{};
    for (int i = 0; i < 22; ++i) a.in[i] = (const float*)d_in[i];
    a.out = (float*)d_out; a.ws = (unsigned char*)d_ws;
    for (int li = 0; li < N_LAUNCHES; ++li) {
        a.ph_lo = (N_LAUNCHES == 1) ? 0 : li; a.ph_hi = (N_LAUNCHES == 1) ? N_PHASES : li + 1; a.li = li;
        hipLaunchKernelGGL(fwd_kernel, dim3(grid), dim3(NWAVES * 64), LDS_BYTES, stream, a);
    }
}
```

Baseline: 1.345 ms.

## Run sample-stream chain on dedicated workgroups alongside prompt attention and conv

Splits the grid in phase 2: 64 workgroups run the whole sample (decode) path end to end (projection, attention, conv, out-proj, FFN with split-K down-projection, final norm) using local sub-barriers, while the rest process prompt attention and conv through per-XCD atomic work queues. The prompt GEMM phases now cover only prompt rows. This removes the sample rows' small, poorly shaped tiles from the global phases and overlaps them with the prompt attention stage, and the dynamic dequeue is meant to balance the uneven causal attention work. It adds spin-wait sub-barriers and partial-sum slabs, and it hardcodes a 256-CU grid.

```diff
diff --git a/kernel.hip b/kernel.hip
--- a/kernel.hip
+++ b/kernel.hip
@@ -15,8 +15,8 @@
 __host__ __device__ __forceinline__ void stage_rc(int b, int& R, int& C) { const int st = b / 1024, sb = b % 1024, swz = sb ^ (((sb >> 9) & 1) << 5); R = (st >> 1) * 16 + swz / 64; C = (st & 1) * 32 + (swz % 64) / 2; }
 __host__ __device__ __forceinline__ int perm32(int rho) { const int n = rho >> 4, i = rho & 15; return 8 * (i >> 2) + 4 * n + (i & 3); }
 
-struct Unit { int pm, pn; };
-struct Gemm { const bf16_t* A; const bf16_t* Bt; int M, N, K; };
+struct Unit { int pm, pn, kz; };
+struct Gemm { const bf16_t* A; const bf16_t* Bt; int M, N, K; int ld; };
 
 struct StaticOrder {
     int nM, nN, nwg, G, c;
@@ -25,13 +25,20 @@
         const long L = (long)i * G + c; if (L >= nwg) return false;
         int wgid = (int)L; { const int q = nwg / NXCD, r = nwg % NXCD, xcd = wgid % NXCD, off = wgid / NXCD; wgid = (xcd < r ? xcd * (q + 1) : r * (q + 1) + (xcd - r) * q) + off; }
         const int nig = WGM * nN, gid = wgid / nig, fm = gid * WGM, gsz = (nM - fm) < WGM ? (nM - fm) : WGM;
-        u.pm = fm + ((wgid % nig) % gsz); u.pn = (wgid % nig) / gsz; return true;
+        u.pm = fm + ((wgid % nig) % gsz); u.pn = (wgid % nig) / gsz; u.kz = 0; return true;
     }
     __device__ __forceinline__ void a_ready(const Unit&) const {}
     __device__ __forceinline__ void done(const Unit&) const {}
 };
 
 
+struct ListOrder {
+    int n, S, c, nN, nKz;
+    __device__ bool next(int i, Unit& u) const { const int j = c + i * S; if (j >= n) return false; u.kz = j % nKz; const int t = j / nKz; u.pn = t % nN; u.pm = t / nN; return true; }
+    __device__ __forceinline__ void a_ready(const Unit&) const {}
+    __device__ __forceinline__ void done(const Unit&) const {}
+};
+
 __device__ __forceinline__ unsigned cvt_pk_bf16(float lo, float hi) { unsigned r; asm volatile("v_cvt_pk_bf16_f32 %0, %1, %2" : "=v"(r) : "v"(lo), "v"(hi)); return r; }
 __device__ __forceinline__ u32x4 pack8(const f32x4 v0, const f32x4 v1) { u32x4 w; w.x = cvt_pk_bf16(v0[0], v0[1]); w.y = cvt_pk_bf16(v0[2], v0[3]); w.z = cvt_pk_bf16(v1[0], v1[1]); w.w = cvt_pk_bf16(v1[2], v1[3]); return w; }
 __device__ __forceinline__ float sigmoidf_fast(float g) { return __builtin_amdgcn_rcpf(1.0f + __builtin_amdgcn_exp2f(-1.4426950408889634f * g)); }
@@ -41,9 +48,9 @@
 
 struct EpiProj {
     static constexpr bool PERM = true, AFTER_DRAIN = false;
-    bf16_t *Q, *Kp, *Vp, *Kc, *Vc, *U; float *okp, *ovp, *oks, *ovs; float qscale;
+    bf16_t *Q, *Kb, *Vb, *U; float *ok, *ov; float qscale; bool sample;
     __device__ __forceinline__ void operator()(const f32x4 (&acc)[2][2][4][2], const Unit& u, int wr, int wc, int fr, int fq) const {
-        const int pn = u.pn; const bool sample = u.pm >= PROMPT_ROWS / BM;
+        const int pn = u.pn;
         const int row0 = u.pm * BM + wr * 64 + fr, cl = wc * 32 + 8 * fq;
         if (pn < 2) {
 #pragma unroll
@@ -58,11 +65,11 @@
             for (int ai = 0; ai < 2; ++ai)
 #pragma unroll
                 for (int m = 0; m < 4; ++m) { const int R = row0 + ai * HALF + m * 16;
-                    if (!sample) { bf16_t* bp = (isV ? Vp : Kp) + (size_t)R * 512 + c0; float* fp = (isV ? ovp : okp) + (size_t)R * 512 + c0;
+                    if (!sample) { bf16_t* bp = (isV ? Vb : Kb) + (size_t)R * 512 + c0; float* fp = (isV ? ov : ok) + (size_t)R * 512 + c0;
 #pragma unroll
                         for (int bj = 0; bj < 2; ++bj) { const f32x4 v0 = acc[ai][bj][m][0], v1 = acc[ai][bj][m][1];
                             *(u32x4*)(bp + bj * HALF) = pack8(v0, v1); *(f32x4*)(fp + bj * HALF) = v0; *(f32x4*)(fp + bj * HALF + 4) = v1; } }
-                    else { float* fp = (isV ? ovs : oks) + (size_t)(R - PROMPT_ROWS) * 512 + c0;
+                    else { float* fp = (isV ? ov : ok) + (size_t)R * 512 + c0;
 #pragma unroll
                         for (int bj = 0; bj < 2; ++bj) { *(f32x4*)(fp + bj * HALF) = acc[ai][bj][m][0]; *(f32x4*)(fp + bj * HALF + 4) = acc[ai][bj][m][1]; } } }
         } else {
@@ -79,10 +86,10 @@
 };
 struct EpiRes1 {
     static constexpr bool PERM = true, AFTER_DRAIN = false;
-    const float* resP; const float* resS; bf16_t* XB; float* ssq;
+    const float* res; bf16_t* XB; float* ssq;
     __device__ __forceinline__ void operator()(const f32x4 (&acc)[2][2][4][2], const Unit& u, int wr, int wc, int fr, int fq) const {
         const int row0 = u.pm * BM + wr * 64 + fr, col0 = u.pn * BM + wc * 32 + 8 * fq;
-        const float* rbase = (u.pm >= PROMPT_ROWS / BM) ? resS - (size_t)PROMPT_ROWS * 1024 : resP;
+        const float* rbase = res;
 #pragma unroll
         for (int ai = 0; ai < 2; ++ai)
 #pragma unroll
@@ -132,16 +139,32 @@
     }
 };
 
+struct EpiPartial {
+    static constexpr bool PERM = false, AFTER_DRAIN = false;
+    float* slab; size_t slab_stride;
+    __device__ __forceinline__ void operator()(const f32x4 (&acc)[2][2][4][2], const Unit& u, int wr, int wc, int fr, int fq) const {
+        const int row0 = u.pm * BM + wr * 64 + fr, col0 = u.pn * BM + wc * 32 + 4 * fq; float* base = slab + (size_t)u.kz * slab_stride;
+#pragma unroll
+        for (int ai = 0; ai < 2; ++ai)
+#pragma unroll
+            for (int m = 0; m < 4; ++m) { float* rp = base + (size_t)(row0 + ai * HALF + m * 16) * 1024 + col0;
+#pragma unroll
+                for (int bj = 0; bj < 2; ++bj)
+#pragma unroll
+                    for (int n = 0; n < 2; ++n) *(f32x4*)(rp + bj * HALF + n * 16) = acc[ai][bj][m][n]; }
+    }
+};
+
 template <class Epi, class Sched, bool ALIGN_EPI = false, bool SP2 = false>
 __device__ __forceinline__ void gemm_phase(PG8_LAS unsigned char* lds, const Gemm g, const Sched& S, const Epi& E) {
     const int tid = threadIdx.x, wid = __builtin_amdgcn_readfirstlane(tid >> 6), lane = tid & 63, wr = wid >> 2, wc = wid & 3, fr = lane & 15, fq = lane >> 4;
-    const int K = g.K, nt = K / BK;
+    const int K = g.K, nt = K / BK, LD = g.ld ? g.ld : g.K;
     unsigned voffA[2], voffB[2];
 #pragma unroll
     for (int i = 0; i < 2; ++i) { int R, C; stage_rc(tid * 16 + i * 8192, R, C); const int Rb = Epi::PERM ? ((R & ~31) + perm32(R & 31)) : R;
-        voffA[i] = (unsigned)(R * K + C) * 2u; voffB[i] = (unsigned)(Rb * K + C) * 2u; }
+        voffA[i] = (unsigned)(R * LD + C) * 2u; voffB[i] = (unsigned)(Rb * LD + C) * 2u; }
     const size_t kstep = (size_t)(BK * 2);
-    const size_t hstep = (size_t)HALF * K * 2;
+    const size_t hstep = (size_t)HALF * LD * 2;
     const size_t tstep = 2 * hstep;
     const unsigned ldsw = (unsigned)wid * 1024u;
     const int aoff = lds_byte(wr * 64 + fr, fq * 8), boff = lds_byte(wc * 32 + fr, fq * 8);
@@ -169,7 +192,7 @@
 #pragma unroll
                 for (int n = 0; n < 2; ++n) acc[a][b][m][n] = (f32x4){0.f, 0.f, 0.f, 0.f};
     bf16x8 At[4][2], B0[2][2], B1[2][2];
-    const char* cA = (const char*)g.A + (size_t)cur.pm * tstep; const char* cB = (const char*)g.Bt + (size_t)cur.pn * tstep;
+    const char* cA = (const char*)g.A + (size_t)cur.pm * tstep + (size_t)cur.kz * K * 2; const char* cB = (const char*)g.Bt + (size_t)cur.pn * tstep + (size_t)cur.kz * K * 2;
     S.a_ready(cur);
     if constexpr (SP2) {
         PG8_STAGE(PG8_SB(0, 0), cB, voffB); PG8_STAGE(PG8_SB(0, 1), cB + hstep, voffB); PG8_STAGE(PG8_SA(0, 0), cA, voffA); PG8_STAGE(PG8_SA(0, 1), cA + hstep, voffA);
@@ -186,7 +209,7 @@
     }
     for (;;) {
         const bool has_next = S.next(ui + 1, nxt);
-        const char* nA = has_next ? (const char*)g.A + (size_t)nxt.pm * tstep : cA; const char* nB = has_next ? (const char*)g.Bt + (size_t)nxt.pn * tstep : cB;
+        const char* nA = has_next ? (const char*)g.A + (size_t)nxt.pm * tstep + (size_t)nxt.kz * K * 2 : cA; const char* nB = has_next ? (const char*)g.Bt + (size_t)nxt.pn * tstep + (size_t)nxt.kz * K * 2 : cB;
         for (int t = 0; t < nt; t += 2) {
             const bool last = (t == nt - 2);
             const char* a1 = cA + (size_t)(t + 1) * kstep;
@@ -677,26 +700,31 @@
     for (int R = gw; R < MROWS; R += NGW) rms_row<true>(x_row(F, R), F.ln1_g, F.XN + (size_t)R * DM, F.lane);
 }
 
-__device__ __forceinline__ void attn_phase(Frame& F) {
+__device__ __forceinline__ float attn_setup(Frame& F) {
     LAS float* tab = (LAS float*)(F.lds + att::L_TAB);
     for (int i = F.tid; i < 4 * 192; i += NWAVES * 64) { const int h = i / 192, d = i % 192 - 128; tab[i] = F.rel_bias[att::t5_bucket(d) * NH + h] * LOG2E; }
     float s1 = 0.f, s2 = 0.f;
     for (int i = 0; i < 64; ++i) { s1 += F.lq1[i] * F.lk1[i]; s2 += F.lq2[i] * F.lk2[i]; }
-    const float lam = expf(s1) - expf(s2) + LAM_INIT;
-    __syncthreads();
-    for (int pg = F.vcu; pg < 256; pg += F.G) {
-        const int bh = pg >> 2, s = pg & 3, b = bh >> 2, h = bh & 3;
-        for (int i = 0; i < 4; ++i) { const int qb = (i == 0) ? 15 - s : (i == 1) ? 8 + s : (i == 2) ? 7 - s : s;
-            att::AUnit u; u.Q = F.Q + (size_t)(b * TP + 128 * qb) * 512; u.K = F.Kp + (size_t)b * TP * 512; u.V = F.Vp + (size_t)b * TP * 512; u.O = F.AC + (size_t)(b * TP + 128 * qb) * 1024;
-            u.h = h; u.NT = 2 * qb + 2; u.nkeys = 64 * u.NT; u.qpos0 = 128 * qb; u.nrb = 4;
-            att::attn_unit(u, F.lds, lam, F.subln_g); }
-    }
-    for (int su = F.vcu; su < NSEQ_S * NH; su += F.G) {
-        const int b = su >> 2, h = su & 3;
-        atts::SUnit u; u.Kc = F.cache_k + (size_t)b * PAST * 512; u.Vc = F.cache_v + (size_t)b * PAST * 512; u.Kn = F.out + O_KS + (size_t)b * TS * 512; u.Vn = F.out + O_VS + (size_t)b * TS * 512;
-        u.Q = F.Q + (size_t)(pg8::PROMPT_ROWS + b * TS) * 512; u.O = F.AC + (size_t)(pg8::PROMPT_ROWS + b * TS) * 1024; u.h = h;
-        atts::sattn_unit(u, F.lds, lam, F.subln_g);
-    }
+    __syncthreads();
+    return expf(s1) - expf(s2) + LAM_INIT;
+}
+__device__ __forceinline__ void prompt_attn_unit(Frame& F, int bh, int qb, float lam) {
+    const int b = bh >> 2, h = bh & 3;
+    att::AUnit u; u.Q = F.Q + (size_t)(b * TP + 128 * qb) * 512; u.K = F.Kp + (size_t)b * TP * 512; u.V = F.Vp + (size_t)b * TP * 512; u.O = F.AC + (size_t)(b * TP + 128 * qb) * 1024;
+    u.h = h; u.NT = 2 * qb + 2; u.nkeys = 64 * u.NT; u.qpos0 = 128 * qb; u.nrb = 4;
+    att::attn_unit(u, F.lds, lam, F.subln_g);
+}
+__device__ __forceinline__ void sample_attn_unit(Frame& F, int su, float lam) {
+    const int b = su >> 2, h = su & 3;
+    atts::SUnit u; u.Kc = F.cache_k + (size_t)b * PAST * 512; u.Vc = F.cache_v + (size_t)b * PAST * 512; u.Kn = F.out + O_KS + (size_t)b * TS * 512; u.Vn = F.out + O_VS + (size_t)b * TS * 512;
+    u.Q = F.Q + (size_t)(pg8::PROMPT_ROWS + b * TS) * 512; u.O = F.AC + (size_t)(pg8::PROMPT_ROWS + b * TS) * 1024; u.h = h;
+    atts::sattn_unit(u, F.lds, lam, F.subln_g);
+}
+__device__ __forceinline__ int dequeue(Frame& F, gu32* head) {
+    __syncthreads();
+    if (F.tid == 0) F.MISC[16] = __hip_atomic_fetch_add(head, 1u, RLX_AGENT);
+    __syncthreads();
+    return (int)F.MISC[16];
 }
 
 template <int NPRE, bool HP> __device__ __forceinline__ void conv_load(float (&u0)[38], float (&u1)[38], const bf16* up, const float* pp) {
@@ -706,16 +734,20 @@
         else if (HP) { const float2 v = *(const float2*)(pp + (size_t)i * WB); u0[i] = v.x; u1[i] = v.y; }
         else { u0[i] = 0.f; u1[i] = 0.f; } }
 }
-__device__ __forceinline__ void conv_phase(Frame& F) {
+struct ConvW { float w0[CW], w1[CW]; float2 bdw, lg, lb; };
+__device__ __forceinline__ void conv_load_w(Frame& F, ConvW& cw) {
+    const int c = 2 * (F.tid & 255);
+#pragma unroll
+    for (int j = 0; j < CW; ++j) { const float2 ww = *(const float2*)(F.w_dw + j * WB + c); cw.w0[j] = ww.x; cw.w1[j] = ww.y; }
+    cw.bdw = *(const float2*)(F.b_dw + c); cw.lg = *(const float2*)(F.cln_g + c); cw.lb = *(const float2*)(F.cln_b + c);
+}
+__device__ __forceinline__ void conv_unit(Frame& F, const ConvW& cw, int un) {
     LAS float* red = (LAS float*)(F.lds + 96 * 1024);
     LAS float* stat = red + 128;
     const int cp = F.tid & 255, rh = F.wave >> 2, c = 2 * cp;
-    float w0[CW], w1[CW];
-#pragma unroll
-    for (int j = 0; j < CW; ++j) { const float2 ww = *(const float2*)(F.w_dw + j * WB + c); w0[j] = ww.x; w1[j] = ww.y; }
-    const float2 bdw = *(const float2*)(F.b_dw + c), lg = *(const float2*)(F.cln_g + c), lb = *(const float2*)(F.cln_b + c);
-    constexpr int NU_P = NSEQ_P * (TP / 16), NU_S = NSEQ_S * (TS / 16);
-    for (int un = F.vcu; un < NU_P + NU_S; un += F.G) {
+    const float2 bdw = cw.bdw, lg = cw.lg, lb = cw.lb;
+    constexpr int NU_P = NSEQ_P * (TP / 16);
+    {
         int b, t0, T, rowbase; const float* pre = nullptr; float* ost;
         if (un < NU_P) { b = un / (TP / 16); t0 = (un % (TP / 16)) * 16; T = TP; rowbase = b * TP; ost = F.out + O_CP + (size_t)b * CPAD * WB; }
         else { const int s = un - NU_P; b = s >> 1; t0 = (s & 1) * 16; T = TS; rowbase = pg8::PROMPT_ROWS + b * TS; pre = F.state_conv + (size_t)b * CPAD * WB; ost = F.out + O_CS + (size_t)b * CPAD * WB; }
@@ -730,7 +762,7 @@
 #pragma unroll
         for (int i = 0; i < 8; ++i) { float a0 = bdw.x, a1 = bdw.y;
 #pragma unroll
-            for (int j = 0; j < CW; ++j) { a0 += w0[j] * u0[i + j]; a1 += w1[j] * u1[i + j]; }
+            for (int j = 0; j < CW; ++j) { a0 += cw.w0[j] * u0[i + j]; a1 += cw.w1[j] * u1[i + j]; }
             y0[i] = a0; y1[i] = a1; }
 #pragma unroll
         for (int i = 0; i < 8; ++i) { const float s1 = dpp_wave_sum63(y0[i] + y1[i]), s2 = dpp_wave_sum63(y0[i] * y0[i] + y1[i] * y1[i]);
@@ -751,10 +783,89 @@
     }
 }
 
+constexpr int CW_QA = 8192, CW_QC = 8192 + 1024, CW_SBAR = 8192 + 2048;
+constexpr int N_SAMPLE_WG = 64;
+
+__device__ __forceinline__ void host_phase(Frame& F) {
+    const float lam = attn_setup(F);
+    const int x = (int)(blockIdx.x & 7);
+    gu32* qa = F.ctl + CW_QA + 64 * x; gu32* qc = F.ctl + CW_QC + 64 * x;
+    for (;;) { const int a = dequeue(F, qa); if (a >= 128) break; prompt_attn_unit(F, 8 * (a & 7) + x, 15 - (a >> 3), lam); }
+    ConvW cw; conv_load_w(F, cw);
+    for (;;) { const int c = dequeue(F, qc); if (c >= 256) break; conv_unit(F, cw, (x + 8 * (c >> 7)) * (TP / 16) + (c & 127)); }
+}
+
+__device__ __forceinline__ void sub_barrier(Frame& F, unsigned target) {
+    VM_WAIT(); __syncthreads();
+    if (F.tid == 0) {
+        gu32* cnt = F.ctl + CW_SBAR;
+        __builtin_amdgcn_fence(__ATOMIC_RELEASE, "agent"); VM_WAIT();
+        __hip_atomic_fetch_add(cnt, 1u, RLX_AGENT);
+        unsigned sp = 0;
+        while (__hip_atomic_load(cnt, RLX_AGENT) < target) { __builtin_amdgcn_s_sleep(1); if (++sp > (1u << 22)) { __hip_atomic_store(F.ctl + CW_TMO, 1u, RLX_AGENT); break; } }
+        __builtin_amdgcn_fence(__ATOMIC_ACQUIRE, "agent"); VM_WAIT();
+    }
+    __syncthreads();
+}
+
+__device__ __forceinline__ void sample_chain(Frame& F, int sc, int S) {
+    constexpr size_t R0 = pg8::PROMPT_ROWS;
+    const float QSCALE = 0.125f * LOG2E;
+    float* slab = (float*)F.Kc;
+    bf16* HS = F.Vc;
+    {
+        pg8::Gemm g{F.XN + R0 * DM, F.Win_t, TS * NSEQ_S, INCOLS, DM, 0}; pg8::ListOrder L{40, S, sc, 10, 1};
+        pg8::EpiProj E{F.Q + R0 * 512, nullptr, nullptr, F.U + R0 * 512, F.out + O_KS, F.out + O_VS, QSCALE, true};
+        pg8::gemm_phase<pg8::EpiProj, pg8::ListOrder, true, true>(F.lds + RING_OFF, g, L, E);
+    }
+    sub_barrier(F, (unsigned)S * 1u);
+    {
+        const float lam = attn_setup(F);
+        for (int su = sc; su < NSEQ_S * NH; su += S) sample_attn_unit(F, su, lam);
+        ConvW cw; conv_load_w(F, cw);
+        for (int un = NSEQ_P * (TP / 16) + sc; un < NSEQ_P * (TP / 16) + NSEQ_S * (TS / 16); un += S) conv_unit(F, cw, un);
+    }
+    sub_barrier(F, (unsigned)S * 2u);
+    {
+        pg8::Gemm g{F.AC + R0 * DM, F.Wout_t, TS * NSEQ_S, DM, DM, 0}; pg8::ListOrder L{16, S, sc, 4, 1};
+        pg8::EpiRes1 E{F.xs, F.XN + R0 * DM, F.ssq + R0 * 16};
+        pg8::gemm_phase<pg8::EpiRes1, pg8::ListOrder, true, true>(F.lds + RING_OFF, g, L, E);
+    }
+    sub_barrier(F, (unsigned)S * 3u);
+    {
+        pg8::Gemm g{F.XN + R0 * DM, F.Wup_t, TS * NSEQ_S, DFF, DM, 0}; pg8::ListOrder L{64, S, sc, 16, 1};
+        pg8::EpiRelu2 E{HS, DFF, F.ssq + R0 * 16, EPS};
+        pg8::gemm_phase<pg8::EpiRelu2, pg8::ListOrder, true, true>(F.lds + RING_OFF, g, L, E);
+    }
+    sub_barrier(F, (unsigned)S * 4u);
+    {
+        pg8::Gemm g{HS, F.Wdn_t, TS * NSEQ_S, DM, DM, DFF}; pg8::ListOrder L{64, S, sc, 4, 4};
+        pg8::EpiPartial E{slab, (size_t)TS * NSEQ_S * DM};
+        pg8::gemm_phase<pg8::EpiPartial, pg8::ListOrder, true, true>(F.lds + RING_OFF, g, L, E);
+    }
+    sub_barrier(F, (unsigned)S * 5u);
+    {
+        const int gw = sc * NWAVES + F.wave, NGW = S * NWAVES;
+        for (int r = gw; r < TS * NSEQ_S; r += NGW) {
+            const GAS unsigned long long* xb = (const GAS unsigned long long*)(F.XN + (R0 + r) * DM) + F.lane; const GAS f32x4* gr = (const GAS f32x4*)F.lnf_g + F.lane;
+            f32x4 v[4]; float s = 0.f;
+#pragma unroll
+            for (int j = 0; j < 4; ++j) { const unsigned long long w = xb[64 * j]; const unsigned lo = (unsigned)w, hi = (unsigned)(w >> 32);
+                v[j] = (f32x4){__builtin_bit_cast(float, lo << 16), __builtin_bit_cast(float, lo & 0xffff0000u), __builtin_bit_cast(float, hi << 16), __builtin_bit_cast(float, hi & 0xffff0000u)};
+#pragma unroll
+                for (int k = 0; k < 4; ++k) v[j] += ((const GAS f32x4*)(slab + (size_t)k * TS * NSEQ_S * DM + (size_t)r * DM))[F.lane + 64 * j];
+                s += (v[j].x * v[j].x + v[j].y * v[j].y) + (v[j].z * v[j].z + v[j].w * v[j].w); }
+            const float rstd = 1.0f / sqrtf(wave_sum(s) * (1.0f / 1024.0f) + EPS);
+#pragma unroll
+            for (int j = 0; j < 4; ++j) ((GAS f32x4*)(F.out + O_YS + (size_t)r * DM))[F.lane + 64 * j] = v[j] * rstd * gr[64 * j];
+        }
+    }
+}
+
 #ifndef MK_N_LAUNCHES
 #define MK_N_LAUNCHES 1
 #endif
-constexpr int N_PHASES = 8;
+constexpr int N_PHASES = 7;
 constexpr int N_LAUNCHES = MK_N_LAUNCHES;
 struct Args { const float* in[22]; float* out; unsigned char* ws; int ph_lo, ph_hi, li, pad; };
 __global__ void __launch_bounds__(NWAVES * 64, 2) fwd_kernel(Args args) {
@@ -787,35 +898,36 @@
 #define NREP(k) (((k) == REP_PHASE) ? 1 + REP_N : 1)
     const float QSCALE = 0.125f * LOG2E;
 
-    if (IN(0)) for (int rep = 0; rep < NREP(0); ++rep) { p0_prologue(F); SEAM(0); }
-    if (IN(1)) for (int rep = 0; rep < NREP(1); ++rep) {
-        pg8::Gemm g{F.XN, F.Win_t, MROWS, INCOLS, DM}; pg8::StaticOrder S; S.init(MROWS, INCOLS, F.G, (int)blockIdx.x);
-        pg8::EpiProj E{F.Q, F.Kp, F.Vp, F.Kc, F.Vc, F.U, F.out + O_KP, F.out + O_VP, F.out + O_KS, F.out + O_VS, QSCALE};
-        pg8::gemm_phase<pg8::EpiProj, pg8::StaticOrder, true, true>(F.lds + RING_OFF, g, S, E);
+    const int S = N_SAMPLE_WG, bx = (int)blockIdx.x;
+    if (IN(0)) { p0_prologue(F); SEAM(0); }
+    if (IN(1)) {
+        pg8::Gemm g{F.XN, F.Win_t, pg8::PROMPT_ROWS, INCOLS, DM, 0}; pg8::StaticOrder S1; S1.init(pg8::PROMPT_ROWS, INCOLS, F.G, bx);
+        pg8::EpiProj E{F.Q, F.Kp, F.Vp, F.U, F.out + O_KP, F.out + O_VP, QSCALE, false};
+        pg8::gemm_phase<pg8::EpiProj, pg8::StaticOrder, true, true>(F.lds + RING_OFF, g, S1, E);
         SEAM(1);
     }
-    if (IN(2)) { for (int rep = 0; rep < NREP(2); ++rep) attn_phase(F); for (int rep = 0; rep < NREP(8); ++rep) conv_phase(F); SEAM(2); }
-    if (IN(3)) for (int rep = 0; rep < NREP(3); ++rep) {
-        pg8::Gemm g{F.AC, F.Wout_t, MROWS, DM, DM}; pg8::StaticOrder S; S.init(MROWS, DM, F.G, (int)blockIdx.x);
-        pg8::EpiRes1 E{F.xp, F.xs, F.XN, F.ssq};
-        pg8::gemm_phase<pg8::EpiRes1, pg8::StaticOrder, true, true>(F.lds + RING_OFF, g, S, E);
+    if (IN(2)) { if (bx < F.G - S) host_phase(F); else sample_chain(F, bx - (F.G - S), S); SEAM(2); }
+    if (IN(3)) {
+        pg8::Gemm g{F.AC, F.Wout_t, pg8::PROMPT_ROWS, DM, DM, 0}; pg8::StaticOrder S1; S1.init(pg8::PROMPT_ROWS, DM, F.G, bx);
+        pg8::EpiRes1 E{F.xp, F.XN, F.ssq};
+        pg8::gemm_phase<pg8::EpiRes1, pg8::StaticOrder, true, true>(F.lds + RING_OFF, g, S1, E);
         SEAM(3);
     }
-    if (IN(5)) for (int rep = 0; rep < NREP(5); ++rep) {
-        pg8::Gemm g{F.XN, F.Wup_t, MROWS, DFF, DM}; pg8::StaticOrder S; S.init(MROWS, DFF, F.G, (int)blockIdx.x);
+    if (IN(4)) {
+        pg8::Gemm g{F.XN, F.Wup_t, pg8::PROMPT_ROWS, DFF, DM, 0}; pg8::StaticOrder S1; S1.init(pg8::PROMPT_ROWS, DFF, F.G, bx);
         pg8::EpiRelu2 E{F.H, DFF, F.ssq, EPS};
-        pg8::gemm_phase<pg8::EpiRelu2, pg8::StaticOrder, true, true>(F.lds + RING_OFF, g, S, E);
+        pg8::gemm_phase<pg8::EpiRelu2, pg8::StaticOrder, true, true>(F.lds + RING_OFF, g, S1, E);
+        SEAM(4);
+    }
+    if (IN(5)) {
+        pg8::Gemm g{F.H, F.Wdn_t, pg8::PROMPT_ROWS, DM, DFF, 0}; pg8::StaticOrder S1; S1.init(pg8::PROMPT_ROWS, DM, F.G, bx);
+        pg8::EpiRes2 E{F.XN, F.out};
+        pg8::gemm_phase<pg8::EpiRes2, pg8::StaticOrder, true, true>(F.lds + RING_OFF, g, S1, E);
         SEAM(5);
     }
     if (IN(6)) {
-        pg8::Gemm g{F.H, F.Wdn_t, MROWS, DM, DFF}; pg8::StaticOrder S; S.init(MROWS, DM, F.G, (int)blockIdx.x);
-        pg8::EpiRes2 E{F.XN, F.out};
-        pg8::gemm_phase<pg8::EpiRes2, pg8::StaticOrder, true, true>(F.lds + RING_OFF, g, S, E);
-        SEAM(6);
-    }
-    if (IN(7)) {
         const int gw = F.vcu * NWAVES + F.wave, NGW = F.G * NWAVES;
-        for (int R = gw; R < MROWS; R += NGW) rms_row<false>(F.out + (size_t)R * DM, F.lnf_g, F.out + (size_t)R * DM, F.lane);
+        for (int R = gw; R < pg8::PROMPT_ROWS; R += NGW) rms_row<false>(F.out + (size_t)R * DM, F.lnf_g, F.out + (size_t)R * DM, F.lane);
     }
 #undef IN
 #undef SEAM
@@ -831,6 +943,7 @@
         if (hipOccupancyMaxActiveBlocksPerMultiprocessor(&per_cu, (const void*)fwd_kernel, NWAVES * 64, LDS_BYTES) != hipSuccess || per_cu < 1) { fprintf(stderr, "kernel_launch: occupancy query reports %d blocks per CU\n", per_cu); }
         (void)hipGetLastError();
         grid = cus;
+        if (grid != 256) { fprintf(stderr, "kernel_launch: built for a 256-CU device, found %d CUs; nothing launched\n", cus); grid = -1; return; }
     }
     if (grid < 0) return;
     (void)hipMemsetAsync((char*)d_ws + WS_CTL, 0, CTL_ZERO_BYTES, stream);
```

Result: faster. 1.207 ms (-10.3%).
